# Performance work log

Measured on AMD Instinct MI355X. Metric: run time of the kernel, lower is better.

## Reference

```python
"""Hybrid backbone block for a diffusion / flow-matching generator over latent tokens.

Two trunk layers. Each layer: half-step SwiGLU FFN -> parallel token mixers (multi-scale pooling,
GQA with qk-RMSNorm and 2-D axial rotary, chunked spatial-gating MLP) merged by per-branch sigmoid
gates -> half-step SwiGLU FFN. Every sub-layer is pre-RMSNorm + adaLN (shift, scale, gate) from SiLU(c)
for latent tokens and from SiLU(c_ctx) for context tokens. Context tokens share the trunk weights and
form an un-noised prefix: they read only context tokens; latent tokens read all context keys in attention.

Inputs:  x (BATCH, SEQ, D_MODEL), c (BATCH, D_MODEL), ctx (BATCH, CTX_LEN, D_MODEL), c_ctx (D_MODEL,)
         plus per-layer weights stacked on a leading DEPTH axis.
Output:  (BATCH, SEQ, D_MODEL) latent stream after the final RMSNorm.
"""
import jax, jax.numpy as jnp
from jax import lax

D_MODEL = 1024
BATCH = 16
SEQ = 2048
DEPTH = 2

GRID_W = 64
CTX_LEN = 256
N_HEADS = 8
N_KV_HEADS = 2
HEAD_DIM = 64
ATTN_WIDTH = N_HEADS * HEAD_DIM
KV_WIDTH = N_KV_HEADS * HEAD_DIM
Q_BLOCK = 128
ROPE_THETA = 10000.0
POOL_WINDOWS = (2, 4, 8, 16)
POOL_GROUPS = 4
POOL_GROUP_DIM = 64
POOL_WIDTH = POOL_GROUPS * POOL_GROUP_DIM
SGU_GROUPS = 4
SGU_GROUP_DIM = 64
SGU_WIDTH = SGU_GROUPS * SGU_GROUP_DIM
CHUNK = 128
N_BRANCHES = 3
D_FF = 2816
EPS = 1e-6
N_MOD = 9
OFF_Q = 0
OFF_K = OFF_Q + ATTN_WIDTH
OFF_V = OFF_K + KV_WIDTH
OFF_POOL = OFF_V + KV_WIDTH
OFF_SGU = OFF_POOL + POOL_WIDTH
OFF_GATE = OFF_SGU + 2 * SGU_WIDTH
IN_COLS = OFF_GATE + N_BRANCHES * D_MODEL


def rms_norm(x, g):
    xf = x.astype(jnp.float32)
    y = xf * lax.rsqrt(jnp.mean(xf * xf, axis=-1, keepdims=True) + EPS)
    return (y * g.astype(jnp.float32)).astype(x.dtype)


def modulate(x, g, shift, scale):
    return rms_norm(x, g) * (1 + scale) + shift


def adaln(cond, w, b):
    mod = jax.nn.silu(cond) @ w + b
    return jnp.split(mod[..., None, :], N_MOD, axis=-1)


def swiglu(x, w13, w2):
    a, b = jnp.split(x @ w13, 2, axis=-1)
    return (jax.nn.silu(a) * b) @ w2


def split_cols(p):
    return (p[..., OFF_Q:OFF_K], p[..., OFF_K:OFF_V], p[..., OFF_V:OFF_POOL],
            p[..., OFF_POOL:OFF_SGU], p[..., OFF_SGU:OFF_GATE], p[..., OFF_GATE:IN_COLS])


def axial_rope_tables(L):
    rows = L // GRID_W
    row = jnp.broadcast_to(jnp.arange(rows, dtype=jnp.int32)[:, None], (rows, GRID_W)).reshape(-1)
    col = jnp.broadcast_to(jnp.arange(GRID_W, dtype=jnp.int32)[None, :], (rows, GRID_W)).reshape(-1)
    half = HEAD_DIM // 2
    inv_freq = ROPE_THETA ** (-jnp.arange(0, half, 2, dtype=jnp.float32) / half)
    ang = jnp.stack([row.astype(jnp.float32)[:, None] * inv_freq[None, :],
                     col.astype(jnp.float32)[:, None] * inv_freq[None, :]])
    return jnp.cos(ang), jnp.sin(ang)


def rope_1d(x, cos, sin):
    cos = cos.astype(x.dtype)[None, :, None, :]
    sin = sin.astype(x.dtype)[None, :, None, :]
    x1, x2 = jnp.split(x, 2, axis=-1)
    return jnp.concatenate([x1 * cos - x2 * sin, x2 * cos + x1 * sin], axis=-1)


def apply_axial_rope(x, cos, sin):
    xr, xc = jnp.split(x, 2, axis=-1)
    return jnp.concatenate([rope_1d(xr, cos[0], sin[0]), rope_1d(xc, cos[1], sin[1])], axis=-1)


def gqa_softmax(q, k, v):
    s = jnp.einsum('bqkgd,bskd->bkgqs', q, k).astype(jnp.float32) * (HEAD_DIM ** -0.5)
    p = jax.nn.softmax(s, axis=-1).astype(v.dtype)
    return jnp.einsum('bkgqs,bskd->bqkgd', p, v)


def latent_attention(q, k_lat, v_lat, k_ctx, v_ctx):
    B, L = q.shape[0], q.shape[1]
    G = N_HEADS // N_KV_HEADS
    k_all = jnp.concatenate([k_lat, k_ctx], axis=1)
    v_all = jnp.concatenate([v_lat, v_ctx], axis=1)
    nblk = L // Q_BLOCK
    qb = q.reshape(B, nblk, Q_BLOCK, N_KV_HEADS, G, HEAD_DIM).transpose(1, 0, 2, 3, 4, 5)
    out = lax.map(lambda qblk: gqa_softmax(qblk, k_all, v_all), qb)
    return out.transpose(1, 0, 2, 3, 4, 5).reshape(B, L, ATTN_WIDTH)


def context_attention(q, k, v):
    B, C = q.shape[0], q.shape[1]
    G = N_HEADS // N_KV_HEADS
    out = gqa_softmax(q.reshape(B, C, N_KV_HEADS, G, HEAD_DIM), k, v)
    return out.reshape(B, C, ATTN_WIDTH)


def pool_mix(x, w, scale):
    B, L = x.shape[0], x.shape[1]
    xg = x.reshape(B, L, POOL_GROUPS, POOL_GROUP_DIM)
    xf = xg.astype(jnp.float32)
    cs = jnp.concatenate([jnp.zeros((B, 1, POOL_GROUPS, POOL_GROUP_DIM), jnp.float32),
                          jnp.cumsum(xf, axis=1)], axis=1)
    t = jnp.arange(L, dtype=jnp.int32)
    means = []
    for gi, win in enumerate(POOL_WINDOWS):
        lo = jnp.clip(t - win // 2, 0, L)
        hi = jnp.clip(t + win // 2, 0, L)
        cnt = (hi - lo).astype(jnp.float32)[None, :, None]
        means.append((cs[:, hi, gi] - cs[:, lo, gi]) / cnt)
    pooled = (jnp.stack(means, axis=2) - xf).astype(x.dtype)
    y = jnp.einsum('blgc,gcd->blgd', pooled, w).reshape(B, L, POOL_WIDTH)
    return y * scale


def sgu_mix(uv, norm_g, w_s, b_s):
    B, L = uv.shape[0], uv.shape[1]
    u, v = jnp.split(jax.nn.gelu(uv), 2, axis=-1)
    v = rms_norm(v, norm_g)
    vc = v.reshape(B, L // CHUNK, CHUNK, SGU_GROUPS, SGU_GROUP_DIM)
    s = jnp.einsum('gts,bnsgc->bntgc', w_s, vc) + b_s.T[None, None, :, :, None]
    return u * s.reshape(B, L, SGU_WIDTH)


def merge_branches(pool_out, attn_out, sgu_out, gate_logits, w_br_pool, w_br_attn, w_br_sgu, w_out):
    g = jax.nn.sigmoid(gate_logits)
    merged = (g[..., :D_MODEL] * (pool_out @ w_br_pool)
              + g[..., D_MODEL:2 * D_MODEL] * (attn_out @ w_br_attn)
              + g[..., 2 * D_MODEL:] * (sgu_out @ w_br_sgu))
    return merged @ w_out


def setup_inputs(seed: int = 0) -> dict:
    key = jax.random.key(seed)
    ks = jax.random.split(key, 26)
    f32 = jnp.float32

    def nrm(k, shape, scale):
        return jax.random.normal(k, shape, f32) * scale

    def gain(k, shape):
        return 1.0 + 0.05 * jax.random.normal(k, shape, f32)

    D = D_MODEL
    return {
        'x': nrm(ks[0], (BATCH, SEQ, D), 1.0),
        'c': nrm(ks[1], (BATCH, D), 1.0),
        'ctx': nrm(ks[2], (BATCH, CTX_LEN, D), 1.0),
        'c_ctx': nrm(ks[3], (D,), 1.0),
        'w_ada': nrm(ks[4], (DEPTH, D, N_MOD * D), 0.5 * D ** -0.5),
        'b_ada': nrm(ks[5], (DEPTH, N_MOD * D), 0.02),
        'norm_ffn1': gain(ks[6], (DEPTH, D)),
        'ffn1_w13': nrm(ks[7], (DEPTH, D, 2 * D_FF), D ** -0.5),
        'ffn1_w2': nrm(ks[8], (DEPTH, D_FF, D), D_FF ** -0.5),
        'norm_mix': gain(ks[9], (DEPTH, D)),
        'w_in': nrm(ks[10], (DEPTH, D, IN_COLS), D ** -0.5),
        'q_norm': gain(ks[11], (DEPTH, HEAD_DIM)),
        'k_norm': gain(ks[12], (DEPTH, HEAD_DIM)),
        'pool_w': nrm(ks[13], (DEPTH, POOL_GROUPS, POOL_GROUP_DIM, POOL_GROUP_DIM), POOL_GROUP_DIM ** -0.5),
        'pool_scale': gain(ks[14], (DEPTH, POOL_WIDTH)),
        'sgu_norm': gain(ks[15], (DEPTH, SGU_WIDTH)),
        'sgu_w': nrm(ks[16], (DEPTH, SGU_GROUPS, CHUNK, CHUNK), CHUNK ** -0.5),
        'sgu_b': 1.0 + nrm(ks[17], (DEPTH, SGU_GROUPS, CHUNK), 0.02),
        'w_br_pool': nrm(ks[18], (DEPTH, POOL_WIDTH, D), POOL_WIDTH ** -0.5),
        'w_br_attn': nrm(ks[19], (DEPTH, ATTN_WIDTH, D), ATTN_WIDTH ** -0.5),
        'w_br_sgu': nrm(ks[20], (DEPTH, SGU_WIDTH, D), SGU_WIDTH ** -0.5),
        'w_out': nrm(ks[21], (DEPTH, D, D), D ** -0.5),
        'norm_ffn2': gain(ks[22], (DEPTH, D)),
        'ffn2_w13': nrm(ks[23], (DEPTH, D, 2 * D_FF), D ** -0.5),
        'ffn2_w2': nrm(ks[24], (DEPTH, D_FF, D), D_FF ** -0.5),
        'final_norm': gain(ks[25], (D,)),
    }


def reference(x, c, ctx, c_ctx, w_ada, b_ada, norm_ffn1, ffn1_w13, ffn1_w2, norm_mix, w_in,
              q_norm, k_norm, pool_w, pool_scale, sgu_norm, sgu_w, sgu_b, w_br_pool, w_br_attn,
              w_br_sgu, w_out, norm_ffn2, ffn2_w13, ffn2_w2, final_norm):
    B, L = x.shape[0], x.shape[1]
    C = ctx.shape[1]
    cos, sin = axial_rope_tables(L)
    h, hc = x, ctx
    for l in range(DEPTH):
        last = l == DEPTH - 1
        m = adaln(c, w_ada[l], b_ada[l])
        mc = adaln(c_ctx, w_ada[l], b_ada[l])

        h = h + 0.5 * m[2] * swiglu(modulate(h, norm_ffn1[l], m[0], m[1]), ffn1_w13[l], ffn1_w2[l])
        hc = hc + 0.5 * mc[2] * swiglu(modulate(hc, norm_ffn1[l], mc[0], mc[1]), ffn1_w13[l], ffn1_w2[l])

        hn = modulate(h, norm_mix[l], m[3], m[4])
        hnc = modulate(hc, norm_mix[l], mc[3], mc[4])
        q, k, v, pool_in, sgu_in, gate_logits = split_cols(hn @ w_in[l])
        q = apply_axial_rope(rms_norm(q.reshape(B, L, N_HEADS, HEAD_DIM), q_norm[l]), cos, sin)
        k = apply_axial_rope(rms_norm(k.reshape(B, L, N_KV_HEADS, HEAD_DIM), k_norm[l]), cos, sin)
        v = v.reshape(B, L, N_KV_HEADS, HEAD_DIM)
        if last:
            kv_c = hnc @ w_in[l][:, OFF_K:OFF_POOL]
            k_c, v_c = kv_c[..., :KV_WIDTH], kv_c[..., KV_WIDTH:]
        else:
            q_c, k_c, v_c, pool_c, sgu_c, gate_c = split_cols(hnc @ w_in[l])
        k_c = rms_norm(k_c.reshape(B, C, N_KV_HEADS, HEAD_DIM), k_norm[l])
        v_c = v_c.reshape(B, C, N_KV_HEADS, HEAD_DIM)

        attn = latent_attention(q, k, v, k_c, v_c)
        out = merge_branches(pool_mix(pool_in, pool_w[l], pool_scale[l]), attn,
                             sgu_mix(sgu_in, sgu_norm[l], sgu_w[l], sgu_b[l]), gate_logits,
                             w_br_pool[l], w_br_attn[l], w_br_sgu[l], w_out[l])
        h = h + m[5] * out

        if not last:
            q_c = rms_norm(q_c.reshape(B, C, N_HEADS, HEAD_DIM), q_norm[l])
            attn_c = context_attention(q_c, k_c, v_c)
            out_c = merge_branches(pool_mix(pool_c, pool_w[l], pool_scale[l]), attn_c,
                                   sgu_mix(sgu_c, sgu_norm[l], sgu_w[l], sgu_b[l]), gate_c,
                                   w_br_pool[l], w_br_attn[l], w_br_sgu[l], w_out[l])
            hc = hc + mc[5] * out_c
            hc = hc + 0.5 * mc[8] * swiglu(modulate(hc, norm_ffn2[l], mc[6], mc[7]), ffn2_w13[l], ffn2_w2[l])

        h = h + 0.5 * m[8] * swiglu(modulate(h, norm_ffn2[l], m[6], m[7]), ffn2_w13[l], ffn2_w2[l])
    return rms_norm(h, final_norm)
```

## Files before the change

kernel.hip:

```cpp
#include <hip/hip_runtime.h>
#include <hip/hip_cooperative_groups.h>
#include <cstdio>
#include <cstdint>
namespace cg = cooperative_groups;

#ifndef MK_ONE_LAUNCH
#define MK_ONE_LAUNCH 1
#endif

#define LAS __attribute__((address_space(3)))
typedef unsigned short bf16_t;
typedef short bf16x8 __attribute__((ext_vector_type(8)));
typedef float f32x4 __attribute__((ext_vector_type(4)));
typedef float f32x16 __attribute__((ext_vector_type(16)));
typedef unsigned u32x4 __attribute__((ext_vector_type(4)));
typedef unsigned u32x2 __attribute__((ext_vector_type(2)));
typedef float f32x2_t __attribute__((ext_vector_type(2)));
typedef __bf16 bf16x2_t __attribute__((ext_vector_type(2)));

constexpr int DM = 1024, NBATCH = 16, SEQ = 2048, CTXL = 256;
constexpr int TL = NBATCH * SEQ;
constexpr int TC = NBATCH * CTXL;
constexpr int TT = TL + TC;
constexpr int DFF = 2816, NIN = 4608, NPC = 1536, NGC = 3072, NMOD = 9 * DM;
constexpr int KVPOS = SEQ + CTXL;
constexpr float EPS = 1e-6f;
constexpr float QSCALE = 0.125f * 1.4426950408889634f;

constexpr size_t MiB = 1u << 20;
constexpr size_t al256(size_t x) { return (x + 255) & ~(size_t)255; }
constexpr size_t SZ_W13 = (size_t)2 * DFF * DM * 2, SZ_W2 = (size_t)DM * DFF * 2, SZ_WIN = (size_t)NIN * DM * 2, SZ_WSQ = (size_t)DM * DM * 2;
constexpr size_t WS_W13A = 0;
constexpr size_t WS_W2A = WS_W13A + SZ_W13;
constexpr size_t WS_WIN = WS_W2A + SZ_W2;
constexpr size_t WS_WCAT = WS_WIN + SZ_WIN;
constexpr size_t WS_WOUT = WS_WCAT + SZ_WSQ;
constexpr size_t WS_W13B = WS_WOUT + SZ_WSQ;
constexpr size_t WS_W2B = WS_W13B + SZ_W13;
constexpr size_t WS_SGUW = WS_W2B + SZ_W2;
constexpr size_t WS_MOD = al256(WS_SGUW + 4 * 128 * 128 * 2);
constexpr size_t WS_B13A = al256(WS_MOD + (size_t)2 * 17 * NMOD * 4);
constexpr size_t WS_BIN = al256(WS_B13A + (size_t)17 * 2 * DFF * 4);
constexpr size_t WS_B13B = al256(WS_BIN + (size_t)17 * NIN * 4);
constexpr size_t WS_SSQ = al256(WS_B13B + (size_t)17 * 2 * DFF * 4);
constexpr size_t WS_ROPE = al256(WS_SSQ + (size_t)7 * TT * 4);
constexpr size_t WS_HCTX = al256(WS_ROPE + (size_t)SEQ * 32 * 8);
constexpr size_t WS_AP = al256(WS_HCTX + (size_t)TC * DM * 4);
constexpr size_t WS_KB = al256(WS_AP + (size_t)TT * DM * 2);
constexpr size_t WS_VT = al256(WS_KB + (size_t)TT * 128 * 2);
constexpr size_t WS_P = al256(WS_VT + (size_t)NBATCH * 2 * 64 * KVPOS * 2);
constexpr size_t WS_G = al256(WS_P + (size_t)TT * NPC * 2);
constexpr size_t WS_CTL = al256(WS_G + (size_t)TT * NGC * 2);
constexpr size_t WS_END = WS_CTL + 4096;

constexpr int LDS_BYTES = 147456;
constexpr int NPHASES = 23;

__device__ __forceinline__ unsigned cvtpk(float lo, float hi) { f32x2_t v = {lo, hi}; bf16x2_t b = __builtin_convertvector(v, bf16x2_t); return __builtin_bit_cast(unsigned, b); }
__device__ __forceinline__ float bflo(unsigned u) { return __uint_as_float(u << 16); }
__device__ __forceinline__ float bfhi(unsigned u) { return __uint_as_float(u & 0xffff0000u); }
__device__ __forceinline__ float fexp(float x) { return __builtin_amdgcn_exp2f(x * 1.4426950408889634f); }
__device__ __forceinline__ float frcp(float x) { return __builtin_amdgcn_rcpf(x); }
__device__ __forceinline__ float sigm(float x) { return frcp(1.f + fexp(-x)); }
__device__ __forceinline__ float gelu_t(float x) { const float z = 0.7978845608028654f * (x + 0.044715f * x * x * x); return x * frcp(1.f + fexp(-2.f * z)); }
#define LDS_WAIT() asm volatile("s_waitcnt lgkmcnt(0)" ::: "memory")
__device__ __forceinline__ uintptr_t uni64(uintptr_t v) { const unsigned lo = __builtin_amdgcn_readfirstlane((unsigned)v), hi = __builtin_amdgcn_readfirstlane((unsigned)(v >> 32)); return ((uintptr_t)hi << 32) | lo; }

namespace pg8 {
constexpr int BM = 256, BK = 64, HALF = 128, HTB = HALF * BK * 2, STAGE_BYTES = 8 * HTB, NXCD = 8, WGM = 8;
__device__ __forceinline__ int lds_byte(int r, int c) { const int st = (r >> 4) * 2 + (c >> 5), rr = r & 15, cc = c & 31, ob = rr * 64 + cc * 2; return st * 1024 + (ob ^ (((ob >> 9) & 1) << 5)); }
__device__ __forceinline__ void stage_rc(int b, int& R, int& C) { const int st = b / 1024, sb = b % 1024, swz = sb ^ (((sb >> 9) & 1) << 5); R = (st >> 1) * 16 + swz / 64; C = (st & 1) * 32 + (swz % 64) / 2; }
__device__ __forceinline__ int perm32(int rho) { const int n = rho >> 4, i = rho & 15; return 8 * (i >> 2) + 4 * n + (i & 3); }

struct Unit { int pm, pn, k0, nt, tag; };

struct TileSched {
    int c, G, nM1, nN1, n1, pn0_1, n2, pm0_2, pn0_2, nb, ntk;
    __device__ __forceinline__ bool next(int i, Unit& u) const {
        int ti = i, br = 0;
        if (nb == 3) { ti = i / 3; br = i - ti * 3; }
        const int L = ti * G + c;
        if (L < n1) {
            int wgid; { const int q = n1 / NXCD, r = n1 % NXCD, xcd = L % NXCD, off = L / NXCD; wgid = (xcd < r ? xcd * (q + 1) : r * (q + 1) + (xcd - r) * q) + off; }
            const int nig = WGM * nN1, gid = wgid / nig, fm = gid * WGM, gsz = (nM1 - fm) < WGM ? (nM1 - fm) : WGM;
            u.pm = fm + ((wgid % nig) % gsz); u.pn = pn0_1 + (wgid % nig) / gsz;
        } else if (L - n1 < n2) { u.pm = pm0_2 + (L - n1); u.pn = pn0_2; }
        else return false;
        if (nb == 3) { u.k0 = br * 256 + (br >> 1) * 256; u.nt = 4 + 4 * (br & 1); }
        else { u.k0 = 0; u.nt = ntk; }
        u.tag = br;
        return true;
    }
};
__device__ __forceinline__ TileSched make_sched(int nM1, int nN1, int K) {
    TileSched s; s.c = blockIdx.x; s.G = gridDim.x; s.nM1 = nM1; s.nN1 = nN1; s.n1 = nM1 * nN1; s.pn0_1 = 0; s.n2 = 0; s.pm0_2 = 0; s.pn0_2 = 0; s.nb = 1;
    s.ntk = K / BK; return s;
}

__device__ __forceinline__ int unit_mb(const Unit& u) { return u.pm < 128 ? (u.pm >> 3) : 16; }

struct EpiSwiGLU {
    bf16_t* act; const float* bias; const float* ssq;
    __device__ __forceinline__ void operator()(const f32x4 (&acc)[2][2][4][2], const Unit& u, int wr, int wc, int fr, int fq) const {
        const int mb = unit_mb(u);
        const float* bp = bias + (size_t)mb * (2 * DFF) + u.pn * 256 + wc * 32 + 8 * fq;
        f32x4 ba[2], bb[2];
#pragma unroll
        for (int n = 0; n < 2; ++n) { ba[n] = *(const f32x4*)(bp + 4 * n); bb[n] = *(const f32x4*)(bp + 128 + 4 * n); }
        const int row0 = u.pm * 256 + wr * 64 + fr;
        bf16_t* op = act + (size_t)row0 * DFF + u.pn * 128 + wc * 32 + 8 * fq;
#pragma unroll
        for (int ai = 0; ai < 2; ++ai)
#pragma unroll
            for (int m = 0; m < 4; ++m) {
                const int ro = ai * 128 + m * 16;
                const float r = __builtin_amdgcn_rsqf(ssq[row0 + ro] * (1.f / DM) + EPS);
                f32x4 a0 = acc[ai][0][m][0] * r + ba[0], a1 = acc[ai][0][m][1] * r + ba[1], b0 = acc[ai][1][m][0] * r + bb[0], b1 = acc[ai][1][m][1] * r + bb[1];
                f32x4 o0, o1;
#pragma unroll
                for (int i = 0; i < 4; ++i) { o0[i] = a0[i] * b0[i] * sigm(a0[i]); o1[i] = a1[i] * b1[i] * sigm(a1[i]); }
                u32x4 w; w.x = cvtpk(o0[0], o0[1]); w.y = cvtpk(o0[2], o0[3]); w.z = cvtpk(o1[0], o1[1]); w.w = cvtpk(o1[2], o1[3]);
                *(u32x4*)(op + (size_t)ro * DFF) = w;
            }
    }
};
struct EpiIn {
    bf16_t* P; bf16_t* G; const float* bias; const float* ssq;
    __device__ __forceinline__ void operator()(const f32x4 (&acc)[2][2][4][2], const Unit& u, int wr, int wc, int fr, int fq) const {
        const int mb = unit_mb(u);
        const int colt = u.pn * 256, cw = wc * 32 + 8 * fq;
        const float* bp = bias + (size_t)mb * NIN + colt + cw;
        f32x4 bv[2][2];
#pragma unroll
        for (int bj = 0; bj < 2; ++bj)
#pragma unroll
            for (int n = 0; n < 2; ++n) bv[bj][n] = *(const f32x4*)(bp + bj * 128 + 4 * n);
        const int row0 = u.pm * 256 + wr * 64 + fr;
        const bool gate = u.pn >= 6;
        bf16_t* base = gate ? G + (size_t)row0 * NGC + (colt - NPC) + cw : P + (size_t)row0 * NPC + colt + cw;
        const size_t ld = gate ? NGC : NPC;
#pragma unroll
        for (int ai = 0; ai < 2; ++ai)
#pragma unroll
            for (int m = 0; m < 4; ++m) {
                const int ro = ai * 128 + m * 16;
                const float r = __builtin_amdgcn_rsqf(ssq[row0 + ro] * (1.f / DM) + EPS);
#pragma unroll
                for (int bj = 0; bj < 2; ++bj) {
                    f32x4 v0 = acc[ai][bj][m][0] * r + bv[bj][0], v1 = acc[ai][bj][m][1] * r + bv[bj][1];
                    if (gate) {
#pragma unroll
                        for (int i = 0; i < 4; ++i) { v0[i] = sigm(v0[i]); v1[i] = sigm(v1[i]); }
                    }
                    u32x4 w; w.x = cvtpk(v0[0], v0[1]); w.y = cvtpk(v0[2], v0[3]); w.z = cvtpk(v1[0], v1[1]); w.w = cvtpk(v1[2], v1[3]);
                    *(u32x4*)(base + (size_t)ro * ld + bj * 128) = w;
                }
            }
    }
};
struct EpiRes {
    uintptr_t hin_l, hin_cd, hout_l, hout_cd; const float* gate; float coef; const float* nrm; const float* scl; float* ssq; bf16_t* Ap;
    __device__ __forceinline__ void operator()(const f32x4 (&acc)[2][2][4][2], const Unit& u, int wr, int wc, int fr, int fq) const {
        const int mb = unit_mb(u);
        const bool lat = u.pm < 128;
        uintptr_t hin_l = this->hin_l, hin_cd = this->hin_cd, hout_l = this->hout_l, hout_cd = this->hout_cd; const float* gate = this->gate; float coef = this->coef;
        const float* nrm = this->nrm; const float* scl = this->scl; float* ssq = this->ssq; bf16_t* Ap = this->Ap;
        hin_l = uni64(hin_l); hin_cd = uni64(hin_cd); hout_l = uni64(hout_l); hout_cd = uni64(hout_cd); gate = (const float*)uni64((uintptr_t)gate); coef = __uint_as_float(__builtin_amdgcn_readfirstlane(__float_as_uint(coef)));
        nrm = (const float*)uni64((uintptr_t)nrm); scl = (const float*)uni64((uintptr_t)scl); ssq = (float*)uni64((uintptr_t)ssq); Ap = (bf16_t*)uni64((uintptr_t)Ap);
        const int col0 = u.pn * 256 + wc * 32 + 8 * fq, row0 = u.pm * 256 + wr * 64 + fr, rowl = lat ? row0 : row0 - TL;
        const float* hi = (const float*)(hin_l + (lat ? (uintptr_t)0 : hin_cd)) + (size_t)rowl * DM + col0;
        float* ho = (float*)(hout_l + (lat ? (uintptr_t)0 : hout_cd)) + (size_t)rowl * DM + col0;
        f32x4 gc[2][2], gs[2][2];
#pragma unroll
        for (int bj = 0; bj < 2; ++bj)
#pragma unroll
            for (int n = 0; n < 2; ++n) {
                gc[bj][n] = *(const f32x4*)(gate + (size_t)mb * NMOD + col0 + 128 * bj + 4 * n) * coef;
                if (Ap) gs[bj][n] = *(const f32x4*)(nrm + col0 + 128 * bj + 4 * n) * (*(const f32x4*)(scl + (size_t)mb * NMOD + col0 + 128 * bj + 4 * n) + 1.f);
                else gs[bj][n] = (f32x4){0.f, 0.f, 0.f, 0.f};
            }
#pragma unroll
        for (int ai = 0; ai < 2; ++ai)
#pragma unroll
            for (int m = 0; m < 4; ++m) {
                const int ro = ai * 128 + m * 16; const size_t off = (size_t)ro * DM;
                float ss = 0.f;
#pragma unroll
                for (int bj = 0; bj < 2; ++bj) {
                    f32x4 h0 = *(const f32x4*)(hi + off + 128 * bj), h1 = *(const f32x4*)(hi + off + 128 * bj + 4);
                    h0 += gc[bj][0] * acc[ai][bj][m][0]; h1 += gc[bj][1] * acc[ai][bj][m][1];
                    *(f32x4*)(ho + off + 128 * bj) = h0; *(f32x4*)(ho + off + 128 * bj + 4) = h1;
                    ss += (h0[0] * h0[0] + h0[1] * h0[1]) + (h0[2] * h0[2] + h0[3] * h0[3]) + (h1[0] * h1[0] + h1[1] * h1[1]) + (h1[2] * h1[2] + h1[3] * h1[3]);
                    if (Ap) { const f32x4 a0 = h0 * gs[bj][0], a1 = h1 * gs[bj][1];
                        u32x4 w; w.x = cvtpk(a0[0], a0[1]); w.y = cvtpk(a0[2], a0[3]); w.z = cvtpk(a1[0], a1[1]); w.w = cvtpk(a1[2], a1[3]);
                        *(u32x4*)(Ap + (size_t)(row0 + ro) * DM + col0 + 128 * bj) = w; }
                }
                ss += __shfl_xor(ss, 16); ss += __shfl_xor(ss, 32);
                if (fq == 0) atomicAdd(ssq + row0 + ro, ss);
            }
    }
};
struct EpiMerge {
    const bf16_t* G; bf16_t* Mg;
    __device__ __forceinline__ void operator()(const f32x4 (&acc)[2][2][4][2], const Unit& u, int wr, int wc, int fr, int fq) const {
        const int br = u.tag, col0 = u.pn * 256 + wc * 32 + 8 * fq, row0 = u.pm * 256 + wr * 64 + fr;
#pragma unroll
        for (int ai = 0; ai < 2; ++ai)
#pragma unroll
            for (int m = 0; m < 4; ++m) {
                const int row = row0 + ai * 128 + m * 16;
#pragma unroll
                for (int bj = 0; bj < 2; ++bj) {
                    const u32x4 g = *(const u32x4*)(G + (size_t)row * NGC + br * 1024 + col0 + 128 * bj);
                    const f32x4 c0 = acc[ai][bj][m][0], c1 = acc[ai][bj][m][1];
                    f32x4 v0, v1;
                    v0[0] = bflo(g.x) * c0[0]; v0[1] = bfhi(g.x) * c0[1]; v0[2] = bflo(g.y) * c0[2]; v0[3] = bfhi(g.y) * c0[3];
                    v1[0] = bflo(g.z) * c1[0]; v1[1] = bfhi(g.z) * c1[1]; v1[2] = bflo(g.w) * c1[2]; v1[3] = bfhi(g.w) * c1[3];
                    bf16_t* mp = Mg + (size_t)row * DM + col0 + 128 * bj;
                    if (br > 0) {
                        const unsigned long long p0 = __hip_atomic_load((const unsigned long long*)mp, __ATOMIC_RELAXED, __HIP_MEMORY_SCOPE_AGENT);
                        const unsigned long long p1 = __hip_atomic_load((const unsigned long long*)mp + 1, __ATOMIC_RELAXED, __HIP_MEMORY_SCOPE_AGENT);
                        const unsigned a = (unsigned)p0, b = (unsigned)(p0 >> 32), c = (unsigned)p1, d = (unsigned)(p1 >> 32);
                        v0[0] += bflo(a); v0[1] += bfhi(a); v0[2] += bflo(b); v0[3] += bfhi(b);
                        v1[0] += bflo(c); v1[1] += bfhi(c); v1[2] += bflo(d); v1[3] += bfhi(d);
                    }
                    u32x4 w; w.x = cvtpk(v0[0], v0[1]); w.y = cvtpk(v0[2], v0[3]); w.z = cvtpk(v1[0], v1[1]); w.w = cvtpk(v1[2], v1[3]);
                    *(u32x4*)mp = w;
                }
            }
    }
};

template <class Epi>
__device__ __forceinline__ void gemm_phase(const int tid, LAS unsigned char* lds, const bf16_t* Ab, int lda, const bf16_t* Bb, int ldb, const TileSched& S, const Epi& E) {
    const int wid = __builtin_amdgcn_readfirstlane(tid >> 6), lane = tid & 63, wr = wid >> 2, wc = wid & 3, fr = lane & 15, fq = lane >> 4;
    unsigned voffA[2], voffB[2];
#pragma unroll
    for (int i = 0; i < 2; ++i) { int R, C; stage_rc(tid * 16 + i * 8192, R, C); const int Rb = (R & ~31) + perm32(R & 31);
        voffA[i] = (unsigned)(R * lda + C) * 2u; voffB[i] = (unsigned)(Rb * ldb + C) * 2u; }
    const size_t kstep = (size_t)(BK * 2);
    const size_t hsA = (size_t)HALF * lda * 2, hsB = (size_t)HALF * ldb * 2;
    const unsigned ldsw = (unsigned)wid * 1024u;
    const int aoff = lds_byte(wr * 64 + fr, fq * 8), boff = lds_byte(wc * 32 + fr, fq * 8);
#define PG8_SA(b, h) (((b) * 2 + (h)) * HTB)
#define PG8_SB(b, h) ((4 + (b) * 2 + (h)) * HTB)
#define PG8_STAGE(bufoff, gbase, voff) do { _Pragma("unroll") for (int _i = 0; _i < 2; ++_i) \
        __builtin_amdgcn_global_load_lds((const unsigned*)((const char*)(gbase) + (voff)[_i]), (LAS unsigned*)(lds + (bufoff) + ldsw + _i * 8192), 16, 0, 0); } while (0)
#define PG8_LDA(dst, b, h) do { _Pragma("unroll") for (int m = 0; m < 4; ++m) _Pragma("unroll") for (int k = 0; k < 2; ++k) dst[m][k] = *(const LAS bf16x8*)(lds + PG8_SA(b, h) + aoff + m * 2048 + k * 1024); } while (0)
#define PG8_LDB(dst, b, h) do { _Pragma("unroll") for (int n = 0; n < 2; ++n) _Pragma("unroll") for (int k = 0; k < 2; ++k) dst[n][k] = *(const LAS bf16x8*)(lds + PG8_SB(b, h) + boff + n * 2048 + k * 1024); } while (0)
#define PG8_MMA(ai, bj, At, Bt) do { __builtin_amdgcn_s_setprio(1); _Pragma("unroll") for (int m = 0; m < 4; ++m) _Pragma("unroll") for (int n = 0; n < 2; ++n) _Pragma("unroll") for (int k = 0; k < 2; ++k) \
        acc[ai][bj][m][n] = __builtin_amdgcn_mfma_f32_16x16x32_bf16(Bt[n][k], At[m][k], acc[ai][bj][m][n], 0, 0, 0); __builtin_amdgcn_s_setprio(0); } while (0)
#define PG8_WAIT_V(n) asm volatile("s_waitcnt vmcnt(" #n ")" ::: "memory")
#define PG8_WAIT_L(n) asm volatile("s_waitcnt lgkmcnt(" #n ")" ::: "memory")
#define PG8_BAR __builtin_amdgcn_s_barrier()
#define PG8_SCHED __builtin_amdgcn_sched_barrier(0)
    Unit cur, nxt; int ui = 0;
    if (!S.next(0, cur)) return;
    f32x4 acc[2][2][4][2];
#pragma unroll
    for (int a = 0; a < 2; ++a)
#pragma unroll
        for (int b = 0; b < 2; ++b)
#pragma unroll
            for (int m = 0; m < 4; ++m)
#pragma unroll
                for (int n = 0; n < 2; ++n) acc[a][b][m][n] = (f32x4){0.f, 0.f, 0.f, 0.f};
    bf16x8 At[4][2], B0[2][2], B1[2][2];
    const char* cA = (const char*)Ab + (size_t)cur.pm * 2 * hsA + (size_t)cur.k0 * 2; const char* cB = (const char*)Bb + (size_t)cur.pn * 2 * hsB + (size_t)cur.k0 * 2;
    PG8_STAGE(PG8_SB(0, 0), cB, voffB); PG8_STAGE(PG8_SB(0, 1), cB + hsB, voffB); PG8_STAGE(PG8_SA(0, 0), cA, voffA); PG8_STAGE(PG8_SA(0, 1), cA + hsA, voffA);
    if (wr == 1) PG8_BAR;
    PG8_WAIT_V(2); PG8_BAR;
    PG8_STAGE(PG8_SB(1, 0), cB + kstep, voffB); PG8_STAGE(PG8_SA(1, 0), cA + kstep, voffA); PG8_STAGE(PG8_SB(1, 1), cB + hsB + kstep, voffB);
    PG8_WAIT_V(6); PG8_BAR;
    for (;;) {
        const bool has_next = S.next(ui + 1, nxt);
        const char* nA = has_next ? (const char*)Ab + (size_t)nxt.pm * 2 * hsA + (size_t)nxt.k0 * 2 : cA;
        const char* nB = has_next ? (const char*)Bb + (size_t)nxt.pn * 2 * hsB + (size_t)nxt.k0 * 2 : cB;
        const int nt = cur.nt;
        for (int t = 0; t < nt; t += 2) {
            const bool last = (t == nt - 2);
            const char* a1 = cA + (size_t)(t + 1) * kstep;
            const char* a2 = last ? nA : cA + (size_t)(t + 2) * kstep; const char* b2 = last ? nB : cB + (size_t)(t + 2) * kstep;
            const char* a3 = a2 + kstep; const char* b3 = b2 + kstep;
            PG8_LDB(B0, 0, 0); PG8_LDB(B1, 0, 1); PG8_SCHED; PG8_LDA(At, 0, 0); PG8_STAGE(PG8_SA(1, 1), a1 + hsA, voffA);
            PG8_WAIT_V(8); PG8_WAIT_L(0); PG8_BAR; PG8_MMA(0, 0, At, B0); PG8_MMA(0, 1, At, B1); PG8_BAR; PG8_SCHED;
            PG8_LDA(At, 0, 1); PG8_STAGE(PG8_SB(0, 0), b2, voffB); PG8_STAGE(PG8_SB(0, 1), b2 + hsB, voffB); PG8_STAGE(PG8_SA(0, 0), a2, voffA);
            PG8_WAIT_V(8); PG8_WAIT_L(0); PG8_BAR; PG8_MMA(1, 0, At, B0); PG8_MMA(1, 1, At, B1); PG8_BAR; PG8_SCHED;
            PG8_LDB(B0, 1, 0); PG8_LDB(B1, 1, 1); PG8_SCHED; PG8_LDA(At, 1, 0); PG8_STAGE(PG8_SA(0, 1), a2 + hsA, voffA);
            PG8_WAIT_V(8); PG8_WAIT_L(0); PG8_BAR; PG8_MMA(0, 0, At, B0); PG8_MMA(0, 1, At, B1); PG8_BAR; PG8_SCHED;
            PG8_LDA(At, 1, 1); PG8_STAGE(PG8_SB(1, 0), b3, voffB); PG8_STAGE(PG8_SB(1, 1), b3 + hsB, voffB); PG8_STAGE(PG8_SA(1, 0), a3, voffA);
            PG8_WAIT_V(8); PG8_WAIT_L(0); PG8_BAR; PG8_MMA(1, 0, At, B0); PG8_MMA(1, 1, At, B1); PG8_BAR; PG8_SCHED;
        }
        if (wr == 0) PG8_BAR;
        E(acc, cur, wr, wc, fr, fq);
        if (!has_next) break;
#pragma unroll
        for (int a = 0; a < 2; ++a)
#pragma unroll
            for (int b = 0; b < 2; ++b)
#pragma unroll
                for (int m = 0; m < 4; ++m)
#pragma unroll
                    for (int n = 0; n < 2; ++n) acc[a][b][m][n] = (f32x4){0.f, 0.f, 0.f, 0.f};
        cur = nxt; cA = nA; cB = nB; ++ui;
        if (wr == 1) PG8_BAR;
    }
    PG8_WAIT_V(0);
    PG8_BAR;
#undef PG8_SA
#undef PG8_SB
#undef PG8_STAGE
#undef PG8_LDA
#undef PG8_LDB
#undef PG8_MMA
#undef PG8_WAIT_V
#undef PG8_WAIT_L
#undef PG8_BAR
#undef PG8_SCHED
}
}

struct Args {
    const float* in[26];
    float* out; unsigned char* ws;
    int ph_lo, ph_hi;
};
enum { I_X = 0, I_C, I_CTX, I_CCTX, I_WADA, I_BADA, I_NFFN1, I_F1W13, I_F1W2, I_NMIX, I_WIN, I_QN, I_KN, I_POOLW, I_POOLS, I_SGUN, I_SGUW, I_SGUB,
       I_WBRP, I_WBRA, I_WBRS, I_WOUT, I_NFFN2, I_F2W13, I_F2W2, I_FNORM };

__device__ __forceinline__ float wave_sum(float v) {
#pragma unroll
    for (int o = 1; o < 64; o <<= 1) v += __shfl_xor(v, o);
    return v;
}

__device__ __forceinline__ void tr_item(const float* W, int N, bf16_t* WT, int ldt, int coloff, int mode13, float* scr, int item, int lane) {
    const int nblk = N / 32, kb = item / nblk, nb = item - kb * nblk, k0 = 64 * kb, n0 = 32 * nb;
#pragma unroll 8
    for (int i = 0; i < 32; ++i) { const int kk = 2 * i + (lane >> 5); scr[kk * 33 + (lane & 31)] = W[(size_t)(k0 + kk) * N + n0 + (lane & 31)]; }
    LDS_WAIT();
    int r0 = n0;
    if (mode13) { const int s = n0 / DFF, rem = n0 - s * DFF, t = rem >> 7, j = rem & 127; r0 = 256 * t + 128 * s + j; }
    const int c = lane & 7;
#pragma unroll
    for (int j = 0; j < 4; ++j) { const int n = (lane >> 3) + 8 * j; const float* s = scr + (8 * c) * 33 + n;
        u32x4 o; o.x = cvtpk(s[0 * 33], s[1 * 33]); o.y = cvtpk(s[2 * 33], s[3 * 33]); o.z = cvtpk(s[4 * 33], s[5 * 33]); o.w = cvtpk(s[6 * 33], s[7 * 33]);
        *(u32x4*)(WT + (size_t)(r0 + n) * ldt + coloff + k0 + 8 * c) = o; }
    LDS_WAIT();
}

__device__ __forceinline__ void convert_weights(const int tid, const Args& a, int l, unsigned char* lds) {
    const int lane = tid & 63, wave = tid >> 6;
    float* scr = (float*)(lds + wave * 8704);
    const int gw = blockIdx.x * 8 + wave, NGW = gridDim.x * 8;
    unsigned char* ws = a.ws;
    constexpr int I13 = (DM / 64) * (2 * DFF / 32), I2 = (DFF / 64) * (DM / 32), IIN = (DM / 64) * (NIN / 32), IOUT = (DM / 64) * (DM / 32), IBA = (512 / 64) * (DM / 32), IBS = (256 / 64) * (DM / 32);
    constexpr int NITEMS = 2 * I13 + 2 * I2 + IIN + IOUT + IBA + IBS;
    for (int it = gw; it < NITEMS; it += NGW) {
        int r = it; const float* W; int N; bf16_t* WT; int ldt = DM, coloff = 0, m13 = 0;
        if (r < 2 * I13) { const bool second = r >= I13; r -= second ? I13 : 0; W = a.in[second ? I_F2W13 : I_F1W13] + (size_t)l * DM * 2 * DFF; N = 2 * DFF; WT = (bf16_t*)(ws + (second ? WS_W13B : WS_W13A)); m13 = 1; }
        else if (r < 2 * I13 + 2 * I2) { r -= 2 * I13; const bool second = r >= I2; r -= second ? I2 : 0; W = a.in[second ? I_F2W2 : I_F1W2] + (size_t)l * DFF * DM; N = DM; WT = (bf16_t*)(ws + (second ? WS_W2B : WS_W2A)); ldt = DFF; }
        else if (r < 2 * I13 + 2 * I2 + IIN) { r -= 2 * I13 + 2 * I2; W = a.in[I_WIN] + (size_t)l * DM * NIN; N = NIN; WT = (bf16_t*)(ws + WS_WIN); }
        else if (r < 2 * I13 + 2 * I2 + IIN + IOUT) { r -= 2 * I13 + 2 * I2 + IIN; W = a.in[I_WOUT] + (size_t)l * DM * DM; N = DM; WT = (bf16_t*)(ws + WS_WOUT); }
        else if (r < 2 * I13 + 2 * I2 + IIN + IOUT + IBA) { r -= 2 * I13 + 2 * I2 + IIN + IOUT; W = a.in[I_WBRA] + (size_t)l * 512 * DM; N = DM; WT = (bf16_t*)(ws + WS_WCAT); coloff = 256; }
        else { r -= 2 * I13 + 2 * I2 + IIN + IOUT + IBA; W = a.in[I_WBRS] + (size_t)l * 256 * DM; N = DM; WT = (bf16_t*)(ws + WS_WCAT); coloff = 768; }
        tr_item(W, N, WT, ldt, coloff, m13, scr, r, lane);
    }
    {
        const float* pw = a.in[I_POOLW] + (size_t)l * 4 * 64 * 64; const float* ps = a.in[I_POOLS] + (size_t)l * 256; const float* wb = a.in[I_WBRP] + (size_t)l * 256 * DM;
        bf16_t* wcat = (bf16_t*)(ws + WS_WCAT);
        for (int it = blockIdx.x * 512 + tid; it < 1024 * 32; it += gridDim.x * 512) {
            const int n = it & 1023, kg = it >> 10, g = kg >> 3, c0 = (kg & 7) * 8;
            float s[8];
#pragma unroll
            for (int i = 0; i < 8; ++i) s[i] = 0.f;
            for (int d = 0; d < 64; ++d) {
                const float wv = wb[(size_t)(g * 64 + d) * DM + n] * ps[g * 64 + d];
#pragma unroll
                for (int i = 0; i < 8; ++i) s[i] += pw[(g * 64 + c0 + i) * 64 + d] * wv;
            }
            u32x4 o; o.x = cvtpk(s[0], s[1]); o.y = cvtpk(s[2], s[3]); o.z = cvtpk(s[4], s[5]); o.w = cvtpk(s[6], s[7]);
            *(u32x4*)(wcat + (size_t)n * DM + kg * 8) = o;
        }
    }
    {
        const float* sw = a.in[I_SGUW] + (size_t)l * 4 * 128 * 128; unsigned* dst = (unsigned*)(ws + WS_SGUW);
        for (int it = blockIdx.x * 512 + tid; it < 4 * 128 * 64; it += gridDim.x * 512) dst[it] = cvtpk(sw[2 * it], sw[2 * it + 1]);
    }
}

__device__ __forceinline__ void compute_biases(const int tid, const Args& a, int l, unsigned char* lds) {
    const int lane = tid & 63, wave = tid >> 6;
    float* sh = (float*)lds;
    const float* modl = (const float*)(a.ws + WS_MOD) + (size_t)l * 17 * NMOD;
    const int gw = blockIdx.x * 8 + wave, NGW = gridDim.x * 8;
    for (int j = 0; j < 3; ++j) {
        __syncthreads();
        for (int i = tid; i < 17 * DM; i += 512) sh[i] = modl[(size_t)(i >> 10) * NMOD + (3 * j) * DM + (i & 1023)];
        __syncthreads();
        const bf16_t* Wt = (const bf16_t*)(a.ws + (j == 0 ? WS_W13A : (j == 1 ? WS_WIN : WS_W13B)));
        float* bo = (float*)(a.ws + (j == 0 ? WS_B13A : (j == 1 ? WS_BIN : WS_B13B)));
        const int N = (j == 1) ? NIN : 2 * DFF;
        for (int n = gw; n < N; n += NGW) {
            float w[16];
#pragma unroll
            for (int c = 0; c < 4; ++c) { const u32x2 v = *(const u32x2*)(Wt + (size_t)n * DM + c * 256 + lane * 4); w[4 * c] = bflo(v.x); w[4 * c + 1] = bfhi(v.x); w[4 * c + 2] = bflo(v.y); w[4 * c + 3] = bfhi(v.y); }
            float mine = 0.f;
#pragma unroll 1
            for (int mb = 0; mb < 17; ++mb) {
                float p = 0.f;
#pragma unroll
                for (int c = 0; c < 4; ++c) { const f32x4 s = *(const f32x4*)(sh + mb * DM + c * 256 + lane * 4); p += w[4 * c] * s[0] + w[4 * c + 1] * s[1] + w[4 * c + 2] * s[2] + w[4 * c + 3] * s[3]; }
                p = wave_sum(p);
                if (lane == mb) mine = p;
            }
            if (lane < 17) bo[(size_t)lane * N + n] = mine;
        }
    }
}

__device__ __forceinline__ void post_phase(const int tid, const Args& a, int l, unsigned char* lds) {
    const int lane = tid & 63, wave = tid >> 6;
    unsigned char* ws = a.ws;
    const bf16_t* P = (const bf16_t*)(ws + WS_P);
    bf16_t* Bcat = (bf16_t*)(ws + WS_AP); bf16_t* kbuf = (bf16_t*)(ws + WS_KB); bf16_t* Vt = (bf16_t*)(ws + WS_VT);
    const float* rope = (const float*)(ws + WS_ROPE);
    const float* qn = a.in[I_QN] + l * 64; const float* kn = a.in[I_KN] + l * 64;
    for (int ch = blockIdx.x; ch < 288; ch += gridDim.x) {
        const bool lat = ch < 256;
        const int b = lat ? (ch >> 4) : ((ch - 256) >> 1), t0 = lat ? (ch & 15) * 128 : ((ch - 256) & 1) * 128, L = lat ? SEQ : CTXL;
        const int Rb = lat ? b * SEQ : TL + b * CTXL, R0 = Rb + t0;
        const bool full = lat || (l == 0);
        {
            const int nh = full ? 10 : 2, hbase = full ? 0 : 8;
            for (int it = tid; it < 128 * nh * 8; it += 512) {
                const int l8 = it & 7, hr = it >> 3, tok = hr / nh, hh = hbase + (hr - tok * nh);
                const int R = R0 + tok; const bool isq = hh < 8;
                const bf16_t* src = P + (size_t)R * NPC + (isq ? hh * 64 : 512 + (hh - 8) * 64) + l8 * 8;
                const u32x4 raw = *(const u32x4*)src;
                float x[8] = {bflo(raw.x), bfhi(raw.x), bflo(raw.y), bfhi(raw.y), bflo(raw.z), bfhi(raw.z), bflo(raw.w), bfhi(raw.w)};
                float ss = 0.f;
#pragma unroll
                for (int i = 0; i < 8; ++i) ss += x[i] * x[i];
                ss += __shfl_xor(ss, 1); ss += __shfl_xor(ss, 2); ss += __shfl_xor(ss, 4);
                const float rinv = __builtin_amdgcn_rsqf(ss * (1.f / 64.f) + EPS);
                const float* gn = (isq ? qn : kn) + l8 * 8;
                float y[8], o[8];
#pragma unroll
                for (int i = 0; i < 8; ++i) y[i] = x[i] * rinv * gn[i];
                const int t = t0 + tok;
                const int half = l8 >> 2, second = (l8 >> 1) & 1, fi0 = (l8 & 1) * 8;
#pragma unroll
                for (int i = 0; i < 8; ++i) {
                    const float partner = __shfl_xor(y[i], 2);
                    if (lat) { const f32x2_t cs = *(const f32x2_t*)(rope + ((size_t)t * 32 + half * 16 + fi0 + i) * 2);
                        o[i] = second ? (y[i] * cs.x + partner * cs.y) : (y[i] * cs.x - partner * cs.y); }
                    else o[i] = y[i];
                }
                const float sc = isq ? QSCALE : 1.f;
                u32x4 w; w.x = cvtpk(o[0] * sc, o[1] * sc); w.y = cvtpk(o[2] * sc, o[3] * sc); w.z = cvtpk(o[4] * sc, o[5] * sc); w.w = cvtpk(o[6] * sc, o[7] * sc);
                bf16_t* dst = isq ? Bcat + (size_t)R * DM + 256 + hh * 64 + l8 * 8 : kbuf + (size_t)R * 128 + (hh - 8) * 64 + l8 * 8;
                *(u32x4*)dst = w;
            }
        }
        {
            bf16_t* vs = (bf16_t*)lds;
            for (int it = tid; it < 128 * 16; it += 512) { const int tok = it >> 4, c = it & 15;
                *(u32x4*)(vs + tok * 136 + c * 8) = *(const u32x4*)(P + (size_t)(R0 + tok) * NPC + 640 + c * 8); }
            __syncthreads();
            const int posbase = lat ? t0 : SEQ + t0;
            for (int it = tid; it < 128 * 16; it += 512) { const int vr = it & 127, pg = it >> 7;
                unsigned short e[8];
#pragma unroll
                for (int i = 0; i < 8; ++i) { const int p = pg * 8 + i; const int kap = (p & ~12) | ((p & 4) << 1) | ((p & 8) >> 1); e[i] = vs[kap * 136 + vr]; }
                u32x4 w; w.x = e[0] | ((unsigned)e[1] << 16); w.y = e[2] | ((unsigned)e[3] << 16); w.z = e[4] | ((unsigned)e[5] << 16); w.w = e[6] | ((unsigned)e[7] << 16);
                *(u32x4*)(Vt + ((size_t)(b * 2 + (vr >> 6)) * 64 + (vr & 63)) * KVPOS + posbase + pg * 8) = w; }
            __syncthreads();
        }
        if (full) {
            {
                unsigned* xs = (unsigned*)lds;
                for (int it = tid; it < 144 * 32; it += 512) { const int rr = it >> 5, c = it & 31; const int s = t0 - 8 + rr;
                    u32x4 v = (u32x4){0u, 0u, 0u, 0u};
                    if (s >= 0 && s < L) v = *(const u32x4*)(P + (size_t)(Rb + s) * NPC + 768 + c * 8);
                    *(u32x4*)(xs + rr * 128 + c * 4) = v; }
                __syncthreads();
                const int cp = tid & 127, tg = tid >> 7, hw = 1 << (cp >> 5);
                for (int tt = tg * 32; tt < tg * 32 + 32; ++tt) {
                    const int t = t0 + tt; const int lo = (t - hw) < 0 ? 0 : (t - hw), hi = (t + hw) > L ? L : (t + hw);
                    float s0 = 0.f, s1 = 0.f;
                    for (int s = lo; s < hi; ++s) { const unsigned v = xs[(s - t0 + 8) * 128 + cp]; s0 += bflo(v); s1 += bfhi(v); }
                    const float ic = 1.f / (float)(hi - lo); const unsigned xv = xs[(tt + 8) * 128 + cp];
                    *(unsigned*)(Bcat + (size_t)(R0 + tt) * DM + 2 * cp) = cvtpk(s0 * ic - bflo(xv), s1 * ic - bfhi(xv));
                }
                __syncthreads();
            }
            {
                bf16_t* vT = (bf16_t*)lds;
                bf16_t* Ws = (bf16_t*)(lds + 69632);
                const float* sn = a.in[I_SGUN] + l * 256;
                for (int it = tid; it < 128 * 32; it += 512) { const int l32 = it & 31, tok = it >> 5;
                    const u32x4 raw = *(const u32x4*)(P + (size_t)(R0 + tok) * NPC + 1280 + l32 * 8);
                    float x[8] = {bflo(raw.x), bfhi(raw.x), bflo(raw.y), bfhi(raw.y), bflo(raw.z), bfhi(raw.z), bflo(raw.w), bfhi(raw.w)};
                    float ss = 0.f;
#pragma unroll
                    for (int i = 0; i < 8; ++i) { x[i] = gelu_t(x[i]); ss += x[i] * x[i]; }
                    ss += __shfl_xor(ss, 1); ss += __shfl_xor(ss, 2); ss += __shfl_xor(ss, 4); ss += __shfl_xor(ss, 8); ss += __shfl_xor(ss, 16);
                    const float rinv = __builtin_amdgcn_rsqf(ss * (1.f / 256.f) + EPS);
#pragma unroll
                    for (int i = 0; i < 8; i += 2) { const unsigned pk = cvtpk(x[i] * rinv * sn[l32 * 8 + i], x[i + 1] * rinv * sn[l32 * 8 + i + 1]);
                        vT[(l32 * 8 + i) * 136 + tok] = (bf16_t)(pk & 0xffffu); vT[(l32 * 8 + i + 1) * 136 + tok] = (bf16_t)(pk >> 16); }
                }
                const int q32 = lane & 31, hi = lane >> 5, cblk = wave & 1, tblk = wave >> 1;
                const float* sb = a.in[I_SGUB] + (size_t)l * 4 * 128;
                for (int g = 0; g < 4; ++g) {
                    __syncthreads();
                    const bf16_t* wsrc = (const bf16_t*)(ws + WS_SGUW) + g * 128 * 128;
                    for (int it = tid; it < 128 * 16; it += 512) { const int r = it >> 4, c = it & 15; *(u32x4*)(Ws + r * 136 + c * 8) = *(const u32x4*)(wsrc + r * 128 + c * 8); }
                    __syncthreads();
                    f32x16 acc;
#pragma unroll
                    for (int r = 0; r < 16; ++r) acc[r] = 0.f;
#pragma unroll
                    for (int ks = 0; ks < 8; ++ks) {
                        const bf16x8 af = *(const bf16x8*)(vT + (g * 64 + cblk * 32 + q32) * 136 + ks * 16 + hi * 8);
                        const bf16x8 bf = *(const bf16x8*)(Ws + (tblk * 32 + q32) * 136 + ks * 16 + hi * 8);
                        acc = __builtin_amdgcn_mfma_f32_32x32x16_bf16(af, bf, acc, 0, 0, 0);
                    }
                    const int tok = tblk * 32 + q32, R = R0 + tok; const float bias = sb[g * 128 + tok];
#pragma unroll
                    for (int rg = 0; rg < 4; ++rg) {
                        const int c4 = g * 64 + cblk * 32 + 8 * rg + 4 * hi;
                        const u32x2 ur = *(const u32x2*)(P + (size_t)R * NPC + 1024 + c4);
                        const float u0 = gelu_t(bflo(ur.x)), u1 = gelu_t(bfhi(ur.x)), u2 = gelu_t(bflo(ur.y)), u3 = gelu_t(bfhi(ur.y));
                        u32x2 w; w.x = cvtpk(u0 * (acc[4 * rg] + bias), u1 * (acc[4 * rg + 1] + bias)); w.y = cvtpk(u2 * (acc[4 * rg + 2] + bias), u3 * (acc[4 * rg + 3] + bias));
                        *(u32x2*)(Bcat + (size_t)R * DM + 768 + c4) = w;
                    }
                }
                __syncthreads();
            }
        }
    }
}

__device__ __forceinline__ void attn_phase(const int tid, const Args& a, int l, unsigned char* lds) {
    const int lane = tid & 63, w = tid >> 6, q32 = lane & 31, hi = lane >> 5;
    bf16_t* Bcat = (bf16_t*)(a.ws + WS_AP); const bf16_t* kbuf = (const bf16_t*)(a.ws + WS_KB); const bf16_t* Vt = (const bf16_t*)(a.ws + WS_VT);
    const int G = gridDim.x, c = blockIdx.x;
    const int per = (1024 + G - 1) / G;
    const int nlat = (c * per >= 1024) ? 0 : ((c + 1) * per > 1024 ? 1024 - c * per : per);
    const int nctx = (l == 0) ? ((128 - c + G - 1) / G > 0 && c < 128 ? (128 - c + G - 1) / G : 0) : 0;
    const int kr = tid >> 3, kc = tid & 7;
    for (int ui = 0; ui < nlat + nctx; ++ui) {
        int b, kvh, qrow0, jt0, NT;
        if (ui < nlat) { const int u = c * per + ui; const int bk = u >> 5, qb = u & 31; b = bk >> 1; kvh = bk & 1; qrow0 = b * SEQ + qb * 64; jt0 = 0; NT = 36; }
        else { const int u = c + (ui - nlat) * G; const int bk = u >> 2, qb = u & 3; b = bk >> 1; kvh = bk & 1; qrow0 = TL + b * CTXL + qb * 64; jt0 = 32; NT = 4; }
        const int head = kvh * 4 + (w >> 1); const int myrow = qrow0 + 32 * (w & 1) + q32;
        bf16_t* qp = Bcat + (size_t)myrow * DM + 256 + head * 64;
        bf16x8 qf[4];
#pragma unroll
        for (int ds = 0; ds < 4; ++ds) qf[ds] = *(const bf16x8*)(qp + 16 * ds + hi * 8);
        const bf16_t* vsrc = Vt + ((size_t)(b * 2 + kvh) * 64 + kr) * KVPOS + kc * 8;
#define KSRC(jt) (kbuf + (size_t)(((jt) < 32 ? b * SEQ + 64 * (jt) : TL + b * CTXL + 64 * ((jt) - 32)) + kr) * 128 + kvh * 64 + kc * 8)
        u32x4 kreg = *(const u32x4*)KSRC(jt0), vreg = *(const u32x4*)(vsrc + 64 * jt0);
        *(u32x4*)(lds + kr * 144 + kc * 16) = kreg; *(u32x4*)(lds + 18432 + kr * 144 + kc * 16) = vreg;
        __syncthreads();
        f32x16 o0, o1;
#pragma unroll
        for (int r = 0; r < 16; ++r) { o0[r] = 0.f; o1[r] = 0.f; }
        float mrun = -1e30f, lrun = 0.f;
        for (int j = 0; j < NT; ++j) {
            if (j + 1 < NT) { kreg = *(const u32x4*)KSRC(jt0 + j + 1); vreg = *(const u32x4*)(vsrc + 64 * (jt0 + j + 1)); }
            const unsigned char* Kb = lds + (j & 1) * 9216; const unsigned char* Vb = lds + 18432 + (j & 1) * 9216;
            f32x16 p0, p1;
#pragma unroll
            for (int r = 0; r < 16; ++r) { p0[r] = 0.f; p1[r] = 0.f; }
#pragma unroll
            for (int ds = 0; ds < 4; ++ds) {
                const bf16x8 k0 = *(const bf16x8*)(Kb + q32 * 144 + ds * 32 + hi * 16);
                const bf16x8 k1 = *(const bf16x8*)(Kb + (32 + q32) * 144 + ds * 32 + hi * 16);
                p0 = __builtin_amdgcn_mfma_f32_32x32x16_bf16(k0, qf[ds], p0, 0, 0, 0);
                p1 = __builtin_amdgcn_mfma_f32_32x32x16_bf16(k1, qf[ds], p1, 0, 0, 0);
            }
            float mx = fmaxf(p0[0], p1[0]);
#pragma unroll
            for (int r = 1; r < 16; ++r) mx = fmaxf(mx, fmaxf(p0[r], p1[r]));
            mx = fmaxf(mx, __shfl_xor(mx, 32));
            const float mnew = fmaxf(mrun, mx); const float alpha = __builtin_amdgcn_exp2f(mrun - mnew); mrun = mnew;
            float ls = 0.f;
#pragma unroll
            for (int r = 0; r < 16; ++r) { p0[r] = __builtin_amdgcn_exp2f(p0[r] - mnew); p1[r] = __builtin_amdgcn_exp2f(p1[r] - mnew); ls += p0[r] + p1[r]; }
            lrun = lrun * alpha + ls;
#pragma unroll
            for (int r = 0; r < 16; ++r) { o0[r] *= alpha; o1[r] *= alpha; }
            u32x4 pw[4];
            pw[0] = (u32x4){cvtpk(p0[0], p0[1]), cvtpk(p0[2], p0[3]), cvtpk(p0[4], p0[5]), cvtpk(p0[6], p0[7])};
            pw[1] = (u32x4){cvtpk(p0[8], p0[9]), cvtpk(p0[10], p0[11]), cvtpk(p0[12], p0[13]), cvtpk(p0[14], p0[15])};
            pw[2] = (u32x4){cvtpk(p1[0], p1[1]), cvtpk(p1[2], p1[3]), cvtpk(p1[4], p1[5]), cvtpk(p1[6], p1[7])};
            pw[3] = (u32x4){cvtpk(p1[8], p1[9]), cvtpk(p1[10], p1[11]), cvtpk(p1[12], p1[13]), cvtpk(p1[14], p1[15])};
#pragma unroll
            for (int s = 0; s < 4; ++s) {
                const bf16x8 v0 = *(const bf16x8*)(Vb + q32 * 144 + s * 32 + hi * 16);
                const bf16x8 v1 = *(const bf16x8*)(Vb + (32 + q32) * 144 + s * 32 + hi * 16);
                const bf16x8 pa = __builtin_bit_cast(bf16x8, pw[s]);
                o0 = __builtin_amdgcn_mfma_f32_32x32x16_bf16(v0, pa, o0, 0, 0, 0);
                o1 = __builtin_amdgcn_mfma_f32_32x32x16_bf16(v1, pa, o1, 0, 0, 0);
            }
            if (j + 1 < NT) { unsigned char* Kn = lds + ((j + 1) & 1) * 9216; *(u32x4*)(Kn + kr * 144 + kc * 16) = kreg; *(u32x4*)(Kn + 18432 + kr * 144 + kc * 16) = vreg; }
            __syncthreads();
        }
#undef KSRC
        lrun += __shfl_xor(lrun, 32);
        const float inv = 1.f / lrun;
#pragma unroll
        for (int rg = 0; rg < 4; ++rg) {
            u32x2 w0; w0.x = cvtpk(o0[4 * rg] * inv, o0[4 * rg + 1] * inv); w0.y = cvtpk(o0[4 * rg + 2] * inv, o0[4 * rg + 3] * inv);
            u32x2 w1; w1.x = cvtpk(o1[4 * rg] * inv, o1[4 * rg + 1] * inv); w1.y = cvtpk(o1[4 * rg + 2] * inv, o1[4 * rg + 3] * inv);
            *(u32x2*)(qp + 8 * rg + 4 * hi) = w0; *(u32x2*)(qp + 32 + 8 * rg + 4 * hi) = w1;
        }
    }
}

__global__ void __launch_bounds__(512, 2) fwd_megakernel(Args a) {
    extern __shared__ __attribute__((aligned(16))) unsigned char lds[];
    cg::grid_group grid = cg::this_grid();
    unsigned char* ws = a.ws;
    float* modraw = (float*)(ws + WS_MOD);
    float* ssq = (float*)(ws + WS_SSQ);
    bf16_t* Ap = (bf16_t*)(ws + WS_AP);
    float* hctx = (float*)(ws + WS_HCTX);
    LAS unsigned char* ldsl = (LAS unsigned char*)lds;

    for (int ph = a.ph_lo; ph < a.ph_hi; ++ph) {
        int tid = threadIdx.x; asm volatile("" : "+v"(tid));
        const int lane = tid & 63, wave = tid >> 6;
        if (ph == 0 || ph == 11) {
          if (ph == 0) {
            for (int i = blockIdx.x * 512 + tid; i < 6 * TT; i += gridDim.x * 512) ssq[TT + i] = 0.f;
            {
                float* rope = (float*)(ws + WS_ROPE);
                for (int i = blockIdx.x * 512 + tid; i < SEQ * 32; i += gridDim.x * 512) {
                    const int t = i >> 5, j = i & 31, fi = j & 15; const float pos = (float)((j < 16) ? (t >> 6) : (t & 63));
                    const float invf = __builtin_amdgcn_exp2f(-(float)fi * (13.287712379549449f / 16.f));
                    const float ang = pos * invf;
                    rope[2 * i] = __cosf(ang); rope[2 * i + 1] = __sinf(ang);
                }
            }
            {
                float* sc = (float*)lds;
                float* red = (float*)(lds + 69632);
                for (int i = tid; i < 17 * DM; i += 512) { const int mb = i >> 10, k = i & 1023; const float cv = mb < 16 ? a.in[I_C][mb * DM + k] : a.in[I_CCTX][k]; sc[i] = cv * sigm(cv); }
                __syncthreads();
                for (int item = blockIdx.x; item < 288; item += gridDim.x) {
                    const int l = item / 144, n0 = (item - l * 144) * 64;
                    const float* wp = a.in[I_WADA] + ((size_t)l * DM + wave * 128) * NMOD + n0 + lane;
                    float acc[17];
#pragma unroll
                    for (int mb = 0; mb < 17; ++mb) acc[mb] = 0.f;
#pragma unroll 4
                    for (int k = 0; k < 128; ++k) { const float wv = wp[(size_t)k * NMOD];
#pragma unroll
                        for (int mb = 0; mb < 17; ++mb) acc[mb] += sc[mb * DM + wave * 128 + k] * wv; }
#pragma unroll
                    for (int mb = 0; mb < 17; ++mb) red[(wave * 17 + mb) * 64 + lane] = acc[mb];
                    __syncthreads();
                    for (int i = tid; i < 17 * 64; i += 512) { const int mb = i >> 6, col = i & 63; float s = a.in[I_BADA][l * NMOD + n0 + col];
#pragma unroll
                        for (int w8 = 0; w8 < 8; ++w8) s += red[(w8 * 17 + mb) * 64 + col];
                        modraw[((size_t)l * 17 + mb) * NMOD + n0 + col] = s; }
                    __syncthreads();
                }
            }
            __syncthreads();
          }
            convert_weights(tid, a, ph == 0 ? 0 : 1, lds);
        } else if (ph == 1 || ph == 12) {
            const int l = ph == 1 ? 0 : 1;
            compute_biases(tid, a, l, lds);
            if (l == 0) {
                const float* nrm = a.in[I_NFFN1]; const int gw = blockIdx.x * 8 + wave, NGW = gridDim.x * 8;
                for (int R = gw; R < TT; R += NGW) {
                    const float* xr = R < TL ? a.in[I_X] + (size_t)R * DM : a.in[I_CTX] + (size_t)(R - TL) * DM;
                    const int mb = R < TL ? (R >> 11) : 16; const float* scl = modraw + (size_t)mb * NMOD + DM;
                    float ss = 0.f;
#pragma unroll
                    for (int c4 = 0; c4 < 4; ++c4) { const int col = c4 * 256 + lane * 4; const f32x4 v = *(const f32x4*)(xr + col);
                        ss += (v[0] * v[0] + v[1] * v[1]) + (v[2] * v[2] + v[3] * v[3]);
                        const f32x4 g = *(const f32x4*)(nrm + col) * (*(const f32x4*)(scl + col) + 1.f), y = v * g;
                        u32x2 w; w.x = cvtpk(y[0], y[1]); w.y = cvtpk(y[2], y[3]); *(u32x2*)(Ap + (size_t)R * DM + col) = w; }
                    ss = wave_sum(ss);
                    if (lane == 0) ssq[R] = ss;
                }
            }
        } else if (ph == 22) {
            const float* fn = a.in[I_FNORM]; const int gw = blockIdx.x * 8 + wave, NGW = gridDim.x * 8;
            for (int R = gw; R < TL; R += NGW) {
                const float r = __builtin_amdgcn_rsqf(ssq[(size_t)6 * TT + R] * (1.f / DM) + EPS);
                float* orow = a.out + (size_t)R * DM;
#pragma unroll
                for (int c4 = 0; c4 < 4; ++c4) { const int col = c4 * 256 + lane * 4; const f32x4 v = *(const f32x4*)(orow + col) * r * *(const f32x4*)(fn + col); *(f32x4*)(orow + col) = v; }
            }
        } else {
            const int l = ph < 11 ? 0 : 1, sp = ph < 11 ? ph - 2 : ph - 13;
            const float* modl = modraw + (size_t)l * 17 * NMOD;
            const int nMall = TT / 256, nMlat = TL / 256;
            const float* hin_l = (l == 0 && sp <= 1) ? a.in[I_X] : a.out; const float* hin_c = (l == 0 && sp <= 1) ? a.in[I_CTX] : hctx;
            if (sp == 0 || sp == 7) {
                const bool f1 = sp == 0; const int nM = (f1 || l == 0) ? nMall : nMlat;
                pg8::TileSched S = pg8::make_sched(nM, 2 * DFF / 256, DM);
                pg8::EpiSwiGLU E{(bf16_t*)(ws + WS_G), (const float*)(ws + (f1 ? WS_B13A : WS_B13B)), ssq + (size_t)(3 * l + (f1 ? 0 : 2)) * TT};
                pg8::gemm_phase(tid, ldsl, Ap, DM, (const bf16_t*)(ws + (f1 ? WS_W13A : WS_W13B)), DM, S, E);
            } else if (sp == 1 || sp == 8 || sp == 6) {
                const int nM = (sp == 1 || l == 0) ? nMall : nMlat;
                const int j = sp == 1 ? 0 : (sp == 6 ? 1 : 2);
                const bool lastg = (l == 1 && sp == 8);
                const int ln = (sp == 8) ? l + 1 : l, jn = (sp == 8) ? 0 : j + 1;
                const float* nrm = lastg ? nullptr : (jn == 0 ? a.in[I_NFFN1] : (jn == 1 ? a.in[I_NMIX] : a.in[I_NFFN2])) + (size_t)ln * DM;
                const float* scl = lastg ? nullptr : modraw + (size_t)ln * 17 * NMOD + (3 * jn + 1) * DM;
                float* ssqn = ssq + (size_t)(3 * l + j + 1) * TT;
                pg8::EpiRes E{(uintptr_t)hin_l, (uintptr_t)hin_c - (uintptr_t)hin_l, (uintptr_t)a.out, (uintptr_t)hctx - (uintptr_t)a.out, modl + (3 * j + 2) * DM, sp == 6 ? 1.0f : 0.5f, nrm, scl, ssqn, lastg ? nullptr : Ap};
                const bool wo = sp == 6; const int Kd = wo ? DM : DFF;
                pg8::TileSched S = pg8::make_sched(nM, DM / 256, Kd);
                pg8::gemm_phase(tid, ldsl, (const bf16_t*)(ws + (wo ? WS_P : WS_G)), Kd, (const bf16_t*)(ws + (wo ? WS_WOUT : (sp == 1 ? WS_W2A : WS_W2B))), Kd, S, E);
            } else if (sp == 2) {
                pg8::TileSched S = pg8::make_sched(l == 0 ? nMall : nMlat, NIN / 256, DM);
                if (l == 1) { S.n2 = TC / 256; S.pm0_2 = nMlat; S.pn0_2 = 2; }
                pg8::EpiIn E{(bf16_t*)(ws + WS_P), (bf16_t*)(ws + WS_G), (const float*)(ws + WS_BIN), ssq + (size_t)(3 * l + 1) * TT};
                pg8::gemm_phase(tid, ldsl, Ap, DM, (const bf16_t*)(ws + WS_WIN), DM, S, E);
            } else if (sp == 3) {
                post_phase(tid, a, l, lds);
            } else if (sp == 4) {
                attn_phase(tid, a, l, lds);
            } else if (sp == 5) {
                pg8::TileSched S = pg8::make_sched(l == 0 ? nMall : nMlat, DM / 256, DM);
                S.nb = 3;
                pg8::EpiMerge E{(const bf16_t*)(ws + WS_G), (bf16_t*)(ws + WS_P)};
                pg8::gemm_phase(tid, ldsl, Ap, DM, (const bf16_t*)(ws + WS_WCAT), DM, S, E);
            }
        }
        if (ph + 1 < a.ph_hi) {
            asm volatile("s_waitcnt vmcnt(0) lgkmcnt(0)" ::: "memory");
            __syncthreads();
            if (ph == a.ph_lo) { if (threadIdx.x == 0) __builtin_amdgcn_fence(__ATOMIC_RELEASE, "agent"); grid.sync(); if (threadIdx.x == 0) __builtin_amdgcn_fence(__ATOMIC_ACQUIRE, "agent"); }
            else if (threadIdx.x == 0) {
                unsigned* ctr = (unsigned*)(ws + WS_CTL);
                __builtin_amdgcn_fence(__ATOMIC_RELEASE, "agent");
                __hip_atomic_fetch_add(ctr, 1u, __ATOMIC_RELAXED, __HIP_MEMORY_SCOPE_AGENT);
                const unsigned target = (unsigned)(ph - a.ph_lo) * gridDim.x;
                while (__hip_atomic_load(ctr, __ATOMIC_RELAXED, __HIP_MEMORY_SCOPE_AGENT) < target) __builtin_amdgcn_s_sleep(2);
                __builtin_amdgcn_fence(__ATOMIC_ACQUIRE, "agent");
            }
            asm volatile("s_waitcnt vmcnt(0)" ::: "memory");
            __syncthreads();
        }
    }
}

extern "C" void kernel_launch(void* const* d_in, const int* in_sizes, int n_in, void* d_out, int out_size, void* d_ws, size_t ws_size, hipStream_t stream) {
    static int grid = 0;
    if (grid == 0) {
        if (n_in != 26 || out_size != TL * DM || ws_size < WS_END) { fprintf(stderr, "kernel_launch: unexpected shapes (n_in %d out %d ws %zu need %zu)\n", n_in, out_size, ws_size, (size_t)WS_END); grid = -1; return; }
        int dev = 0, cus = 0, per_cu = 0;
        if (hipGetDevice(&dev) != hipSuccess || hipDeviceGetAttribute(&cus, hipDeviceAttributeMultiprocessorCount, dev) != hipSuccess) { grid = -1; return; }
        if (hipFuncSetAttribute((const void*)fwd_megakernel, hipFuncAttributeMaxDynamicSharedMemorySize, LDS_BYTES) != hipSuccess) { fprintf(stderr, "kernel_launch: hipFuncSetAttribute failed\n"); grid = -1; return; }
        if (hipOccupancyMaxActiveBlocksPerMultiprocessor(&per_cu, (const void*)fwd_megakernel, 512, LDS_BYTES) != hipSuccess || per_cu < 1) per_cu = 1;
        (void)hipGetLastError();
        grid = cus * per_cu;
    }
    if (grid < 0) return;
    Args a{};
    for (int i = 0; i < 26; ++i) a.in[i] = (const float*)d_in[i];
    a.out = (float*)d_out; a.ws = (unsigned char*)d_ws;
#if MK_ONE_LAUNCH
    a.ph_lo = 0; a.ph_hi = NPHASES;
    if (hipMemsetAsync((char*)d_ws + WS_CTL, 0, 4096, stream) != hipSuccess) { fprintf(stderr, "memset failed\n"); return; }
    void* args[] = {&a};
    hipError_t e = hipLaunchCooperativeKernel((const void*)fwd_megakernel, dim3(grid), dim3(512), args, LDS_BYTES, stream);
    if (e != hipSuccess) fprintf(stderr, "cooperative launch failed: %s (grid %d)\n", hipGetErrorString(e), grid);
#else
    for (int ph = 0; ph < NPHASES; ++ph) {
        a.ph_lo = ph; a.ph_hi = ph + 1;
        hipLaunchKernelGGL(fwd_megakernel, dim3(grid), dim3(512), LDS_BYTES, stream, a);
    }
#endif
}
```

Before: 5.524 ms.

## Add stream-K for down-projection GEMMs, split post-phase work items, double-row attention

The FFN down-projection GEMMs now use a stream-K schedule: leftover tiles are split along K across blocks, partials go through workspace slots, and completion flags gate the fixup. The post-attention phase is restructured into independent SGU, pool, V-transpose and QK work items so the grid balances better, and attention now processes two 32-row sub-blocks per wave. It also adds compile-time profiling hooks (REPEAT_MASK dry runs, EXTRA_BAR) and a larger unroll in the adaLN projection. Stream-K adds flag spinning and extra global traffic for partial sums, and reuses the WS_P buffer as slot storage.

```diff
diff --git a/kernel.hip b/kernel.hip
--- a/kernel.hip
+++ b/kernel.hip
@@ -4,6 +4,12 @@
 #include <cstdint>
 namespace cg = cooperative_groups;
 
+#ifndef REPEAT_MASK
+#define REPEAT_MASK 0
+#endif
+#ifndef EXTRA_BAR
+#define EXTRA_BAR 0
+#endif
 #ifndef MK_ONE_LAUNCH
 #define MK_ONE_LAUNCH 1
 #endif
@@ -51,7 +57,7 @@
 constexpr size_t WS_P = al256(WS_VT + (size_t)NBATCH * 2 * 64 * KVPOS * 2);
 constexpr size_t WS_G = al256(WS_P + (size_t)TT * NPC * 2);
 constexpr size_t WS_CTL = al256(WS_G + (size_t)TT * NGC * 2);
-constexpr size_t WS_END = WS_CTL + 4096;
+constexpr size_t WS_END = WS_CTL + 16384;
 
 constexpr int LDS_BYTES = 147456;
 constexpr int NPHASES = 23;
@@ -72,29 +78,49 @@
 __device__ __forceinline__ void stage_rc(int b, int& R, int& C) { const int st = b / 1024, sb = b % 1024, swz = sb ^ (((sb >> 9) & 1) << 5); R = (st >> 1) * 16 + swz / 64; C = (st & 1) * 32 + (swz % 64) / 2; }
 __device__ __forceinline__ int perm32(int rho) { const int n = rho >> 4, i = rho & 15; return 8 * (i >> 2) + 4 * n + (i & 3); }
 
-struct Unit { int pm, pn, k0, nt, tag; };
+struct Unit { int pm, pn, k0, nt, tag, te; };
 
 struct TileSched {
     int c, G, nM1, nN1, n1, pn0_1, n2, pm0_2, pn0_2, nb, ntk;
+    int sk, P, R, s, e, ttot; float* slots; unsigned* flags; unsigned epoch;
+    __device__ __forceinline__ void map_tile(int L, Unit& u) const {
+        int wgid; { const int q = n1 / NXCD, r = n1 % NXCD, xcd = L % NXCD, off = L / NXCD; wgid = (xcd < r ? xcd * (q + 1) : r * (q + 1) + (xcd - r) * q) + off; }
+        const int nig = WGM * nN1, gid = wgid / nig, fm = gid * WGM, gsz = (nM1 - fm) < WGM ? (nM1 - fm) : WGM;
+        u.pm = fm + ((wgid % nig) % gsz); u.pn = pn0_1 + (wgid % nig) / gsz;
+    }
     __device__ __forceinline__ bool next(int i, Unit& u) const {
+        if (sk) {
+            if (i < R) { map_tile(i * G + c, u); u.k0 = 0; u.nt = ntk; u.tag = 0; u.te = 0; return true; }
+            const int T = s / P + (i - R), base = T * P;
+            const int p0 = (i == R) ? s - base : 0; int p1 = e - base; if (p1 > P) p1 = P;
+            if (p1 <= p0) return false;
+            map_tile(R * G + T, u);
+            u.k0 = p0 * 128; u.nt = 2 * (p1 - p0); u.tag = (p0 > 0) ? 1 : (p1 < P ? 2 : 0); u.te = base + P;
+            return true;
+        }
         int ti = i, br = 0;
         if (nb == 3) { ti = i / 3; br = i - ti * 3; }
         const int L = ti * G + c;
         if (L < n1) {
-            int wgid; { const int q = n1 / NXCD, r = n1 % NXCD, xcd = L % NXCD, off = L / NXCD; wgid = (xcd < r ? xcd * (q + 1) : r * (q + 1) + (xcd - r) * q) + off; }
-            const int nig = WGM * nN1, gid = wgid / nig, fm = gid * WGM, gsz = (nM1 - fm) < WGM ? (nM1 - fm) : WGM;
-            u.pm = fm + ((wgid % nig) % gsz); u.pn = pn0_1 + (wgid % nig) / gsz;
+            map_tile(L, u);
         } else if (L - n1 < n2) { u.pm = pm0_2 + (L - n1); u.pn = pn0_2; }
         else return false;
         if (nb == 3) { u.k0 = br * 256 + (br >> 1) * 256; u.nt = 4 + 4 * (br & 1); }
         else { u.k0 = 0; u.nt = ntk; }
-        u.tag = br;
+        u.tag = (nb == 3) ? br : 0; u.te = 0;
         return true;
     }
 };
 __device__ __forceinline__ TileSched make_sched(int nM1, int nN1, int K) {
     TileSched s; s.c = blockIdx.x; s.G = gridDim.x; s.nM1 = nM1; s.nN1 = nN1; s.n1 = nM1 * nN1; s.pn0_1 = 0; s.n2 = 0; s.pm0_2 = 0; s.pn0_2 = 0; s.nb = 1;
-    s.ntk = K / BK; return s;
+    s.ntk = K / BK; s.sk = 0; s.P = 1; s.R = 0; s.s = 0; s.e = 0; s.ttot = 0; s.slots = nullptr; s.flags = nullptr; s.epoch = 0; return s;
+}
+__device__ __forceinline__ TileSched make_streamk(int nM1, int nN1, int K, float* slots, unsigned* flags, unsigned epoch) {
+    TileSched s = make_sched(nM1, nN1, K);
+    s.sk = 1; s.P = K / (2 * BK); s.R = s.n1 / s.G; s.ttot = (s.n1 - s.R * s.G) * s.P;
+    s.s = (int)((long long)s.c * s.ttot / s.G); s.e = (int)((long long)(s.c + 1) * s.ttot / s.G);
+    s.slots = slots; s.flags = flags; s.epoch = epoch;
+    return s;
 }
 
 __device__ __forceinline__ int unit_mb(const Unit& u) { return u.pm < 128 ? (u.pm >> 3) : 16; }
@@ -159,7 +185,7 @@
     }
 };
 struct EpiRes {
-    uintptr_t hin_l, hin_cd, hout_l, hout_cd; const float* gate; float coef; const float* nrm; const float* scl; float* ssq; bf16_t* Ap;
+    uintptr_t hin_l, hin_cd, hout_l, hout_cd; const float* gate; float coef; const float* nrm; const float* scl; float* ssq; bf16_t* Ap; int dry;
     __device__ __forceinline__ void operator()(const f32x4 (&acc)[2][2][4][2], const Unit& u, int wr, int wc, int fr, int fq) const {
         const int mb = unit_mb(u);
         const bool lat = u.pm < 128;
@@ -175,7 +201,7 @@
         for (int bj = 0; bj < 2; ++bj)
 #pragma unroll
             for (int n = 0; n < 2; ++n) {
-                gc[bj][n] = *(const f32x4*)(gate + (size_t)mb * NMOD + col0 + 128 * bj + 4 * n) * coef;
+                gc[bj][n] = *(const f32x4*)(gate + (size_t)mb * NMOD + col0 + 128 * bj + 4 * n) * (dry ? 0.f : coef);
                 if (Ap) gs[bj][n] = *(const f32x4*)(nrm + col0 + 128 * bj + 4 * n) * (*(const f32x4*)(scl + (size_t)mb * NMOD + col0 + 128 * bj + 4 * n) + 1.f);
                 else gs[bj][n] = (f32x4){0.f, 0.f, 0.f, 0.f};
             }
@@ -196,7 +222,7 @@
                         *(u32x4*)(Ap + (size_t)(row0 + ro) * DM + col0 + 128 * bj) = w; }
                 }
                 ss += __shfl_xor(ss, 16); ss += __shfl_xor(ss, 32);
-                if (fq == 0) atomicAdd(ssq + row0 + ro, ss);
+                if (fq == 0) atomicAdd(ssq + row0 + ro, dry ? 0.f : ss);
             }
     }
 };
@@ -292,7 +318,47 @@
             PG8_WAIT_V(8); PG8_WAIT_L(0); PG8_BAR; PG8_MMA(1, 0, At, B0); PG8_MMA(1, 1, At, B1); PG8_BAR; PG8_SCHED;
         }
         if (wr == 0) PG8_BAR;
-        E(acc, cur, wr, wc, fr, fq);
+        if (S.sk && (cur.tag & 2)) {
+            for (int j = S.c + 1; j < S.G; ++j) {
+                const int sj = (int)((long long)j * S.ttot / S.G); if (sj >= cur.te) break;
+                const int ej = (int)((long long)(j + 1) * S.ttot / S.G); if (ej == sj) continue;
+                unsigned* fl = S.flags + j * 8 + wid;
+                if (lane == 0) { while (__hip_atomic_load(fl, __ATOMIC_RELAXED, __HIP_MEMORY_SCOPE_AGENT) != S.epoch) __builtin_amdgcn_s_sleep(1); }
+                asm volatile("" ::: "memory");
+                const unsigned long long* sp = (const unsigned long long*)(S.slots + (size_t)j * 65536 + wid * 8192) + lane; asm volatile("" : "+v"(sp));
+#pragma unroll
+                for (int a = 0; a < 2; ++a)
+#pragma unroll
+                    for (int b = 0; b < 2; ++b)
+#pragma unroll
+                        for (int m = 0; m < 4; ++m) {
+#pragma unroll
+                            for (int n = 0; n < 2; ++n) {
+                                const unsigned long long v0 = __hip_atomic_load(sp, __ATOMIC_RELAXED, __HIP_MEMORY_SCOPE_AGENT), v1 = __hip_atomic_load(sp + 64, __ATOMIC_RELAXED, __HIP_MEMORY_SCOPE_AGENT);
+                                acc[a][b][m][n][0] += __uint_as_float((unsigned)v0); acc[a][b][m][n][1] += __uint_as_float((unsigned)(v0 >> 32));
+                                acc[a][b][m][n][2] += __uint_as_float((unsigned)v1); acc[a][b][m][n][3] += __uint_as_float((unsigned)(v1 >> 32));
+                                sp += 128; }
+                            if (m & 1) asm volatile("" : "+v"(sp) :: "memory");
+                        }
+            }
+        }
+        if (S.sk && (cur.tag & 1)) {
+            unsigned long long* sp = (unsigned long long*)(S.slots + (size_t)S.c * 65536 + wid * 8192) + lane; asm volatile("" : "+v"(sp));
+#pragma unroll
+            for (int a = 0; a < 2; ++a)
+#pragma unroll
+                for (int b = 0; b < 2; ++b)
+#pragma unroll
+                    for (int m = 0; m < 4; ++m)
+#pragma unroll
+                        for (int n = 0; n < 2; ++n) {
+                            const f32x4 v = acc[a][b][m][n];
+                            __hip_atomic_store(sp, (unsigned long long)__float_as_uint(v[0]) | ((unsigned long long)__float_as_uint(v[1]) << 32), __ATOMIC_RELAXED, __HIP_MEMORY_SCOPE_AGENT);
+                            __hip_atomic_store(sp + 64, (unsigned long long)__float_as_uint(v[2]) | ((unsigned long long)__float_as_uint(v[3]) << 32), __ATOMIC_RELAXED, __HIP_MEMORY_SCOPE_AGENT);
+                            sp += 128; asm volatile("" : "+v"(sp)); }
+            asm volatile("s_waitcnt vmcnt(0)" ::: "memory");
+            if (lane == 0) __hip_atomic_store(S.flags + S.c * 8 + wid, S.epoch, __ATOMIC_RELAXED, __HIP_MEMORY_SCOPE_AGENT);
+        } else E(acc, cur, wr, wc, fr, fq);
         if (!has_next) break;
 #pragma unroll
         for (int a = 0; a < 2; ++a)
@@ -426,61 +492,70 @@
     bf16_t* Bcat = (bf16_t*)(ws + WS_AP); bf16_t* kbuf = (bf16_t*)(ws + WS_KB); bf16_t* Vt = (bf16_t*)(ws + WS_VT);
     const float* rope = (const float*)(ws + WS_ROPE);
     const float* qn = a.in[I_QN] + l * 64; const float* kn = a.in[I_KN] + l * 64;
-    for (int ch = blockIdx.x; ch < 288; ch += gridDim.x) {
-        const bool lat = ch < 256;
-        const int b = lat ? (ch >> 4) : ((ch - 256) >> 1), t0 = lat ? (ch & 15) * 128 : ((ch - 256) & 1) * 128, L = lat ? SEQ : CTXL;
-        const int Rb = lat ? b * SEQ : TL + b * CTXL, R0 = Rb + t0;
-        const bool full = lat || (l == 0);
-        {
-            const int nh = full ? 10 : 2, hbase = full ? 0 : 8;
-            for (int it = tid; it < 128 * nh * 8; it += 512) {
-                const int l8 = it & 7, hr = it >> 3, tok = hr / nh, hh = hbase + (hr - tok * nh);
-                const int R = R0 + tok; const bool isq = hh < 8;
-                const bf16_t* src = P + (size_t)R * NPC + (isq ? hh * 64 : 512 + (hh - 8) * 64) + l8 * 8;
-                const u32x4 raw = *(const u32x4*)src;
-                float x[8] = {bflo(raw.x), bfhi(raw.x), bflo(raw.y), bfhi(raw.y), bflo(raw.z), bfhi(raw.z), bflo(raw.w), bfhi(raw.w)};
-                float ss = 0.f;
-#pragma unroll
-                for (int i = 0; i < 8; ++i) ss += x[i] * x[i];
-                ss += __shfl_xor(ss, 1); ss += __shfl_xor(ss, 2); ss += __shfl_xor(ss, 4);
-                const float rinv = __builtin_amdgcn_rsqf(ss * (1.f / 64.f) + EPS);
-                const float* gn = (isq ? qn : kn) + l8 * 8;
-                float y[8], o[8];
-#pragma unroll
-                for (int i = 0; i < 8; ++i) y[i] = x[i] * rinv * gn[i];
-                const int t = t0 + tok;
-                const int half = l8 >> 2, second = (l8 >> 1) & 1, fi0 = (l8 & 1) * 8;
-#pragma unroll
-                for (int i = 0; i < 8; ++i) {
-                    const float partner = __shfl_xor(y[i], 2);
-                    if (lat) { const f32x2_t cs = *(const f32x2_t*)(rope + ((size_t)t * 32 + half * 16 + fi0 + i) * 2);
-                        o[i] = second ? (y[i] * cs.x + partner * cs.y) : (y[i] * cs.x - partner * cs.y); }
-                    else o[i] = y[i];
-                }
-                const float sc = isq ? QSCALE : 1.f;
-                u32x4 w; w.x = cvtpk(o[0] * sc, o[1] * sc); w.y = cvtpk(o[2] * sc, o[3] * sc); w.z = cvtpk(o[4] * sc, o[5] * sc); w.w = cvtpk(o[6] * sc, o[7] * sc);
-                bf16_t* dst = isq ? Bcat + (size_t)R * DM + 256 + hh * 64 + l8 * 8 : kbuf + (size_t)R * 128 + (hh - 8) * 64 + l8 * 8;
-                *(u32x4*)dst = w;
-            }
-        }
-        {
-            bf16_t* vs = (bf16_t*)lds;
-            for (int it = tid; it < 128 * 16; it += 512) { const int tok = it >> 4, c = it & 15;
-                *(u32x4*)(vs + tok * 136 + c * 8) = *(const u32x4*)(P + (size_t)(R0 + tok) * NPC + 640 + c * 8); }
-            __syncthreads();
-            const int posbase = lat ? t0 : SEQ + t0;
-            for (int it = tid; it < 128 * 16; it += 512) { const int vr = it & 127, pg = it >> 7;
-                unsigned short e[8];
-#pragma unroll
-                for (int i = 0; i < 8; ++i) { const int p = pg * 8 + i; const int kap = (p & ~12) | ((p & 4) << 1) | ((p & 8) >> 1); e[i] = vs[kap * 136 + vr]; }
-                u32x4 w; w.x = e[0] | ((unsigned)e[1] << 16); w.y = e[2] | ((unsigned)e[3] << 16); w.z = e[4] | ((unsigned)e[5] << 16); w.w = e[6] | ((unsigned)e[7] << 16);
-                *(u32x4*)(Vt + ((size_t)(b * 2 + (vr >> 6)) * 64 + (vr & 63)) * KVPOS + posbase + pg * 8) = w; }
-            __syncthreads();
-        }
-        if (full) {
-            {
+    const int nchf = (l == 0) ? 288 : 256;
+    const int nSGU = nchf * 2, nPOOL = nchf, nV = 288, nQK = TT / 64, total = nSGU + nPOOL + nV + nQK;
+    for (int it = blockIdx.x; it < total; it += gridDim.x) {
+        if (it < nSGU + nPOOL + nV) {
+            const int ch = it < nSGU ? (it >> 1) : (it < nSGU + nPOOL ? it - nSGU : it - nSGU - nPOOL);
+            const bool lat = ch < 256;
+            const int b = lat ? (ch >> 4) : ((ch - 256) >> 1), t0 = lat ? (ch & 15) * 128 : ((ch - 256) & 1) * 128, L = lat ? SEQ : CTXL;
+            const int Rb = lat ? b * SEQ : TL + b * CTXL, R0 = Rb + t0;
+            if (it < nSGU) {
+                const int gp = it & 1;
+                bf16_t* vT = (bf16_t*)lds;
+                bf16_t* Ws = (bf16_t*)(lds + 34816);
+                const float* sn = a.in[I_SGUN] + l * 256;
+                {
+                    const bf16_t* wsrc = (const bf16_t*)(ws + WS_SGUW) + gp * 2 * 128 * 128;
+#pragma unroll 4
+                    for (int i2 = tid; i2 < 2 * 128 * 16; i2 += 512) { const int r = i2 >> 4, c = i2 & 15; *(u32x4*)(Ws + r * 136 + c * 8) = *(const u32x4*)(wsrc + r * 128 + c * 8); }
+                }
+#pragma unroll 2
+                for (int i2 = tid; i2 < 128 * 32; i2 += 512) { const int l32 = i2 & 31, tok = i2 >> 5;
+                    const u32x4 raw = *(const u32x4*)(P + (size_t)(R0 + tok) * NPC + 1280 + l32 * 8);
+                    float x[8] = {bflo(raw.x), bfhi(raw.x), bflo(raw.y), bfhi(raw.y), bflo(raw.z), bfhi(raw.z), bflo(raw.w), bfhi(raw.w)};
+                    float ss = 0.f;
+#pragma unroll
+                    for (int i = 0; i < 8; ++i) { x[i] = gelu_t(x[i]); ss += x[i] * x[i]; }
+                    ss += __shfl_xor(ss, 1); ss += __shfl_xor(ss, 2); ss += __shfl_xor(ss, 4); ss += __shfl_xor(ss, 8); ss += __shfl_xor(ss, 16);
+                    const float rinv = __builtin_amdgcn_rsqf(ss * (1.f / 256.f) + EPS);
+                    if ((l32 >> 4) == gp) { const int cl = (l32 & 15) * 8;
+#pragma unroll
+                        for (int i = 0; i < 8; i += 2) { const unsigned pk = cvtpk(x[i] * rinv * sn[l32 * 8 + i], x[i + 1] * rinv * sn[l32 * 8 + i + 1]);
+                            vT[(cl + i) * 136 + tok] = (bf16_t)(pk & 0xffffu); vT[(cl + i + 1) * 136 + tok] = (bf16_t)(pk >> 16); } }
+                }
+                __syncthreads();
+                const int q32 = lane & 31, hi = lane >> 5, cblk = wave & 1, tblk = wave >> 1;
+                const float* sb = a.in[I_SGUB] + (size_t)l * 4 * 128;
+                const int tok = tblk * 32 + q32, R = R0 + tok;
+#pragma unroll
+                for (int g2 = 0; g2 < 2; ++g2) {
+                    const int g = gp * 2 + g2;
+                    u32x2 ur[4];
+#pragma unroll
+                    for (int rg = 0; rg < 4; ++rg) ur[rg] = *(const u32x2*)(P + (size_t)R * NPC + 1024 + g * 64 + cblk * 32 + 8 * rg + 4 * hi);
+                    const float bias = sb[g * 128 + tok];
+                    f32x16 acc;
+#pragma unroll
+                    for (int r = 0; r < 16; ++r) acc[r] = 0.f;
+#pragma unroll
+                    for (int ks = 0; ks < 8; ++ks) {
+                        const bf16x8 af = *(const bf16x8*)(vT + (g2 * 64 + cblk * 32 + q32) * 136 + ks * 16 + hi * 8);
+                        const bf16x8 bf = *(const bf16x8*)(Ws + (g2 * 128 + tblk * 32 + q32) * 136 + ks * 16 + hi * 8);
+                        acc = __builtin_amdgcn_mfma_f32_32x32x16_bf16(af, bf, acc, 0, 0, 0);
+                    }
+#pragma unroll
+                    for (int rg = 0; rg < 4; ++rg) {
+                        const int c4 = g * 64 + cblk * 32 + 8 * rg + 4 * hi;
+                        const float u0 = gelu_t(bflo(ur[rg].x)), u1 = gelu_t(bfhi(ur[rg].x)), u2 = gelu_t(bflo(ur[rg].y)), u3 = gelu_t(bfhi(ur[rg].y));
+                        u32x2 w; w.x = cvtpk(u0 * (acc[4 * rg] + bias), u1 * (acc[4 * rg + 1] + bias)); w.y = cvtpk(u2 * (acc[4 * rg + 2] + bias), u3 * (acc[4 * rg + 3] + bias));
+                        *(u32x2*)(Bcat + (size_t)R * DM + 768 + c4) = w;
+                    }
+                }
+            } else if (it < nSGU + nPOOL) {
                 unsigned* xs = (unsigned*)lds;
-                for (int it = tid; it < 144 * 32; it += 512) { const int rr = it >> 5, c = it & 31; const int s = t0 - 8 + rr;
+#pragma unroll 3
+                for (int i2 = tid; i2 < 144 * 32; i2 += 512) { const int rr = i2 >> 5, c = i2 & 31; const int s = t0 - 8 + rr;
                     u32x4 v = (u32x4){0u, 0u, 0u, 0u};
                     if (s >= 0 && s < L) v = *(const u32x4*)(P + (size_t)(Rb + s) * NPC + 768 + c * 8);
                     *(u32x4*)(xs + rr * 128 + c * 4) = v; }
@@ -493,130 +568,159 @@
                     const float ic = 1.f / (float)(hi - lo); const unsigned xv = xs[(tt + 8) * 128 + cp];
                     *(unsigned*)(Bcat + (size_t)(R0 + tt) * DM + 2 * cp) = cvtpk(s0 * ic - bflo(xv), s1 * ic - bfhi(xv));
                 }
+            } else {
+                bf16_t* vs = (bf16_t*)lds;
+#pragma unroll 4
+                for (int i2 = tid; i2 < 128 * 16; i2 += 512) { const int tok = i2 >> 4, c = i2 & 15;
+                    *(u32x4*)(vs + tok * 136 + c * 8) = *(const u32x4*)(P + (size_t)(R0 + tok) * NPC + 640 + c * 8); }
                 __syncthreads();
-            }
-            {
-                bf16_t* vT = (bf16_t*)lds;
-                bf16_t* Ws = (bf16_t*)(lds + 69632);
-                const float* sn = a.in[I_SGUN] + l * 256;
-                for (int it = tid; it < 128 * 32; it += 512) { const int l32 = it & 31, tok = it >> 5;
-                    const u32x4 raw = *(const u32x4*)(P + (size_t)(R0 + tok) * NPC + 1280 + l32 * 8);
-                    float x[8] = {bflo(raw.x), bfhi(raw.x), bflo(raw.y), bfhi(raw.y), bflo(raw.z), bfhi(raw.z), bflo(raw.w), bfhi(raw.w)};
-                    float ss = 0.f;
-#pragma unroll
-                    for (int i = 0; i < 8; ++i) { x[i] = gelu_t(x[i]); ss += x[i] * x[i]; }
-                    ss += __shfl_xor(ss, 1); ss += __shfl_xor(ss, 2); ss += __shfl_xor(ss, 4); ss += __shfl_xor(ss, 8); ss += __shfl_xor(ss, 16);
-                    const float rinv = __builtin_amdgcn_rsqf(ss * (1.f / 256.f) + EPS);
-#pragma unroll
-                    for (int i = 0; i < 8; i += 2) { const unsigned pk = cvtpk(x[i] * rinv * sn[l32 * 8 + i], x[i + 1] * rinv * sn[l32 * 8 + i + 1]);
-                        vT[(l32 * 8 + i) * 136 + tok] = (bf16_t)(pk & 0xffffu); vT[(l32 * 8 + i + 1) * 136 + tok] = (bf16_t)(pk >> 16); }
-                }
-                const int q32 = lane & 31, hi = lane >> 5, cblk = wave & 1, tblk = wave >> 1;
-                const float* sb = a.in[I_SGUB] + (size_t)l * 4 * 128;
-                for (int g = 0; g < 4; ++g) {
-                    __syncthreads();
-                    const bf16_t* wsrc = (const bf16_t*)(ws + WS_SGUW) + g * 128 * 128;
-                    for (int it = tid; it < 128 * 16; it += 512) { const int r = it >> 4, c = it & 15; *(u32x4*)(Ws + r * 136 + c * 8) = *(const u32x4*)(wsrc + r * 128 + c * 8); }
-                    __syncthreads();
-                    f32x16 acc;
-#pragma unroll
-                    for (int r = 0; r < 16; ++r) acc[r] = 0.f;
-#pragma unroll
-                    for (int ks = 0; ks < 8; ++ks) {
-                        const bf16x8 af = *(const bf16x8*)(vT + (g * 64 + cblk * 32 + q32) * 136 + ks * 16 + hi * 8);
-                        const bf16x8 bf = *(const bf16x8*)(Ws + (tblk * 32 + q32) * 136 + ks * 16 + hi * 8);
-                        acc = __builtin_amdgcn_mfma_f32_32x32x16_bf16(af, bf, acc, 0, 0, 0);
-                    }
-                    const int tok = tblk * 32 + q32, R = R0 + tok; const float bias = sb[g * 128 + tok];
-#pragma unroll
-                    for (int rg = 0; rg < 4; ++rg) {
-                        const int c4 = g * 64 + cblk * 32 + 8 * rg + 4 * hi;
-                        const u32x2 ur = *(const u32x2*)(P + (size_t)R * NPC + 1024 + c4);
-                        const float u0 = gelu_t(bflo(ur.x)), u1 = gelu_t(bfhi(ur.x)), u2 = gelu_t(bflo(ur.y)), u3 = gelu_t(bfhi(ur.y));
-                        u32x2 w; w.x = cvtpk(u0 * (acc[4 * rg] + bias), u1 * (acc[4 * rg + 1] + bias)); w.y = cvtpk(u2 * (acc[4 * rg + 2] + bias), u3 * (acc[4 * rg + 3] + bias));
-                        *(u32x2*)(Bcat + (size_t)R * DM + 768 + c4) = w;
-                    }
-                }
-                __syncthreads();
+                const int posbase = lat ? t0 : SEQ + t0;
+                for (int i2 = tid; i2 < 128 * 16; i2 += 512) { const int vr = i2 & 127, pg = i2 >> 7;
+                    unsigned short e[8];
+#pragma unroll
+                    for (int i = 0; i < 8; ++i) { const int p = pg * 8 + i; const int kap = (p & ~12) | ((p & 4) << 1) | ((p & 8) >> 1); e[i] = vs[kap * 136 + vr]; }
+                    u32x4 w; w.x = e[0] | ((unsigned)e[1] << 16); w.y = e[2] | ((unsigned)e[3] << 16); w.z = e[4] | ((unsigned)e[5] << 16); w.w = e[6] | ((unsigned)e[7] << 16);
+                    *(u32x4*)(Vt + ((size_t)(b * 2 + (vr >> 6)) * 64 + (vr & 63)) * KVPOS + posbase + pg * 8) = w; }
+            }
+            __syncthreads();
+        } else {
+            const int R0 = (it - (nSGU + nPOOL + nV)) * 64; const bool lat = R0 < TL;
+            const bool full = lat || (l == 0);
+            const int nh = full ? 10 : 2, hbase = full ? 0 : 8;
+#pragma unroll 2
+            for (int i2 = tid; i2 < 64 * nh * 8; i2 += 512) {
+                const int l8 = i2 & 7, hr = i2 >> 3, tok = hr / nh, hh = hbase + (hr - tok * nh);
+                const int R = R0 + tok; const bool isq = hh < 8;
+                const bf16_t* src = P + (size_t)R * NPC + (isq ? hh * 64 : 512 + (hh - 8) * 64) + l8 * 8;
+                const u32x4 raw = *(const u32x4*)src;
+                float x[8] = {bflo(raw.x), bfhi(raw.x), bflo(raw.y), bfhi(raw.y), bflo(raw.z), bfhi(raw.z), bflo(raw.w), bfhi(raw.w)};
+                float ss = 0.f;
+#pragma unroll
+                for (int i = 0; i < 8; ++i) ss += x[i] * x[i];
+                ss += __shfl_xor(ss, 1); ss += __shfl_xor(ss, 2); ss += __shfl_xor(ss, 4);
+                const float rinv = __builtin_amdgcn_rsqf(ss * (1.f / 64.f) + EPS);
+                const float* gn = (isq ? qn : kn) + l8 * 8;
+                const f32x4 g0 = *(const f32x4*)gn, g1 = *(const f32x4*)(gn + 4);
+                float y[8], o[8];
+#pragma unroll
+                for (int i = 0; i < 4; ++i) { y[i] = x[i] * rinv * g0[i]; y[4 + i] = x[4 + i] * rinv * g1[i]; }
+                const int t = R & (SEQ - 1);
+                const int half = l8 >> 2, second = (l8 >> 1) & 1, fi0 = (l8 & 1) * 8;
+                const f32x4* rp = (const f32x4*)(rope + ((size_t)t * 32 + half * 16 + fi0) * 2);
+                f32x4 cs[4];
+                if (lat) {
+#pragma unroll
+                    for (int i = 0; i < 4; ++i) cs[i] = rp[i];
+                }
+#pragma unroll
+                for (int i = 0; i < 8; ++i) {
+                    const float partner = __shfl_xor(y[i], 2);
+                    if (lat) { const float cv = cs[i >> 1][(i & 1) * 2], sv = cs[i >> 1][(i & 1) * 2 + 1];
+                        o[i] = second ? (y[i] * cv + partner * sv) : (y[i] * cv - partner * sv); }
+                    else o[i] = y[i];
+                }
+                const float sc = isq ? QSCALE : 1.f;
+                u32x4 w; w.x = cvtpk(o[0] * sc, o[1] * sc); w.y = cvtpk(o[2] * sc, o[3] * sc); w.z = cvtpk(o[4] * sc, o[5] * sc); w.w = cvtpk(o[6] * sc, o[7] * sc);
+                bf16_t* dst = isq ? Bcat + (size_t)R * DM + 256 + hh * 64 + l8 * 8 : kbuf + (size_t)R * 128 + (hh - 8) * 64 + l8 * 8;
+                *(u32x4*)dst = w;
             }
         }
     }
 }
 
-__device__ __forceinline__ void attn_phase(const int tid, const Args& a, int l, unsigned char* lds) {
+__device__ __forceinline__ void attn_phase(const int tid, const Args& a, int l, unsigned char* lds, int dry) {
     const int lane = tid & 63, w = tid >> 6, q32 = lane & 31, hi = lane >> 5;
     bf16_t* Bcat = (bf16_t*)(a.ws + WS_AP); const bf16_t* kbuf = (const bf16_t*)(a.ws + WS_KB); const bf16_t* Vt = (const bf16_t*)(a.ws + WS_VT);
     const int G = gridDim.x, c = blockIdx.x;
-    const int per = (1024 + G - 1) / G;
-    const int nlat = (c * per >= 1024) ? 0 : ((c + 1) * per > 1024 ? 1024 - c * per : per);
-    const int nctx = (l == 0) ? ((128 - c + G - 1) / G > 0 && c < 128 ? (128 - c + G - 1) / G : 0) : 0;
+    const int per = (512 + G - 1) / G;
+    const int nlat = (c * per >= 512) ? 0 : ((c + 1) * per > 512 ? 512 - c * per : per);
+    const int nctx = (l == 0 && c < 64) ? (64 - c + G - 1) / G : 0;
     const int kr = tid >> 3, kc = tid & 7;
     for (int ui = 0; ui < nlat + nctx; ++ui) {
         int b, kvh, qrow0, jt0, NT;
-        if (ui < nlat) { const int u = c * per + ui; const int bk = u >> 5, qb = u & 31; b = bk >> 1; kvh = bk & 1; qrow0 = b * SEQ + qb * 64; jt0 = 0; NT = 36; }
-        else { const int u = c + (ui - nlat) * G; const int bk = u >> 2, qb = u & 3; b = bk >> 1; kvh = bk & 1; qrow0 = TL + b * CTXL + qb * 64; jt0 = 32; NT = 4; }
-        const int head = kvh * 4 + (w >> 1); const int myrow = qrow0 + 32 * (w & 1) + q32;
+        if (ui < nlat) { const int u = c * per + ui; const int bk = u >> 4, qb = u & 15; b = bk >> 1; kvh = bk & 1; qrow0 = b * SEQ + qb * 128; jt0 = 0; NT = 36; }
+        else { const int u = c + (ui - nlat) * G; const int bk = u >> 1, qb = u & 1; b = bk >> 1; kvh = bk & 1; qrow0 = TL + b * CTXL + qb * 128; jt0 = 32; NT = 4; }
+        const int head = kvh * 4 + (w >> 1); const int myrow = qrow0 + 64 * (w & 1) + q32;
         bf16_t* qp = Bcat + (size_t)myrow * DM + 256 + head * 64;
-        bf16x8 qf[4];
-#pragma unroll
-        for (int ds = 0; ds < 4; ++ds) qf[ds] = *(const bf16x8*)(qp + 16 * ds + hi * 8);
+        bf16x8 qf[2][4];
+#pragma unroll
+        for (int sb = 0; sb < 2; ++sb)
+#pragma unroll
+            for (int ds = 0; ds < 4; ++ds) qf[sb][ds] = *(const bf16x8*)(qp + (size_t)sb * 32 * DM + 16 * ds + hi * 8);
         const bf16_t* vsrc = Vt + ((size_t)(b * 2 + kvh) * 64 + kr) * KVPOS + kc * 8;
 #define KSRC(jt) (kbuf + (size_t)(((jt) < 32 ? b * SEQ + 64 * (jt) : TL + b * CTXL + 64 * ((jt) - 32)) + kr) * 128 + kvh * 64 + kc * 8)
         u32x4 kreg = *(const u32x4*)KSRC(jt0), vreg = *(const u32x4*)(vsrc + 64 * jt0);
         *(u32x4*)(lds + kr * 144 + kc * 16) = kreg; *(u32x4*)(lds + 18432 + kr * 144 + kc * 16) = vreg;
         __syncthreads();
-        f32x16 o0, o1;
-#pragma unroll
-        for (int r = 0; r < 16; ++r) { o0[r] = 0.f; o1[r] = 0.f; }
-        float mrun = -1e30f, lrun = 0.f;
+        f32x16 o0[2], o1[2];
+        float mrun[2], lrun[2];
+#pragma unroll
+        for (int sb = 0; sb < 2; ++sb) { mrun[sb] = -1e30f; lrun[sb] = 0.f;
+#pragma unroll
+            for (int r = 0; r < 16; ++r) { o0[sb][r] = 0.f; o1[sb][r] = 0.f; } }
         for (int j = 0; j < NT; ++j) {
             if (j + 1 < NT) { kreg = *(const u32x4*)KSRC(jt0 + j + 1); vreg = *(const u32x4*)(vsrc + 64 * (jt0 + j + 1)); }
             const unsigned char* Kb = lds + (j & 1) * 9216; const unsigned char* Vb = lds + 18432 + (j & 1) * 9216;
-            f32x16 p0, p1;
-#pragma unroll
-            for (int r = 0; r < 16; ++r) { p0[r] = 0.f; p1[r] = 0.f; }
+            f32x16 p0[2], p1[2];
+#pragma unroll
+            for (int sb = 0; sb < 2; ++sb)
+#pragma unroll
+                for (int r = 0; r < 16; ++r) { p0[sb][r] = 0.f; p1[sb][r] = 0.f; }
 #pragma unroll
             for (int ds = 0; ds < 4; ++ds) {
                 const bf16x8 k0 = *(const bf16x8*)(Kb + q32 * 144 + ds * 32 + hi * 16);
                 const bf16x8 k1 = *(const bf16x8*)(Kb + (32 + q32) * 144 + ds * 32 + hi * 16);
-                p0 = __builtin_amdgcn_mfma_f32_32x32x16_bf16(k0, qf[ds], p0, 0, 0, 0);
-                p1 = __builtin_amdgcn_mfma_f32_32x32x16_bf16(k1, qf[ds], p1, 0, 0, 0);
-            }
-            float mx = fmaxf(p0[0], p1[0]);
-#pragma unroll
-            for (int r = 1; r < 16; ++r) mx = fmaxf(mx, fmaxf(p0[r], p1[r]));
-            mx = fmaxf(mx, __shfl_xor(mx, 32));
-            const float mnew = fmaxf(mrun, mx); const float alpha = __builtin_amdgcn_exp2f(mrun - mnew); mrun = mnew;
-            float ls = 0.f;
-#pragma unroll
-            for (int r = 0; r < 16; ++r) { p0[r] = __builtin_amdgcn_exp2f(p0[r] - mnew); p1[r] = __builtin_amdgcn_exp2f(p1[r] - mnew); ls += p0[r] + p1[r]; }
-            lrun = lrun * alpha + ls;
-#pragma unroll
-            for (int r = 0; r < 16; ++r) { o0[r] *= alpha; o1[r] *= alpha; }
-            u32x4 pw[4];
-            pw[0] = (u32x4){cvtpk(p0[0], p0[1]), cvtpk(p0[2], p0[3]), cvtpk(p0[4], p0[5]), cvtpk(p0[6], p0[7])};
-            pw[1] = (u32x4){cvtpk(p0[8], p0[9]), cvtpk(p0[10], p0[11]), cvtpk(p0[12], p0[13]), cvtpk(p0[14], p0[15])};
-            pw[2] = (u32x4){cvtpk(p1[0], p1[1]), cvtpk(p1[2], p1[3]), cvtpk(p1[4], p1[5]), cvtpk(p1[6], p1[7])};
-            pw[3] = (u32x4){cvtpk(p1[8], p1[9]), cvtpk(p1[10], p1[11]), cvtpk(p1[12], p1[13]), cvtpk(p1[14], p1[15])};
+#pragma unroll
+                for (int sb = 0; sb < 2; ++sb) {
+                    p0[sb] = __builtin_amdgcn_mfma_f32_32x32x16_bf16(k0, qf[sb][ds], p0[sb], 0, 0, 0);
+                    p1[sb] = __builtin_amdgcn_mfma_f32_32x32x16_bf16(k1, qf[sb][ds], p1[sb], 0, 0, 0);
+                }
+            }
+            u32x4 pw[2][4];
+#pragma unroll
+            for (int sb = 0; sb < 2; ++sb) {
+                float mx = fmaxf(p0[sb][0], p1[sb][0]);
+#pragma unroll
+                for (int r = 1; r < 16; ++r) mx = fmaxf(mx, fmaxf(p0[sb][r], p1[sb][r]));
+                mx = fmaxf(mx, __shfl_xor(mx, 32));
+                const float mnew = fmaxf(mrun[sb], mx); const float alpha = __builtin_amdgcn_exp2f(mrun[sb] - mnew); mrun[sb] = mnew;
+                float ls = 0.f;
+#pragma unroll
+                for (int r = 0; r < 16; ++r) { p0[sb][r] = __builtin_amdgcn_exp2f(p0[sb][r] - mnew); p1[sb][r] = __builtin_amdgcn_exp2f(p1[sb][r] - mnew); ls += p0[sb][r] + p1[sb][r]; }
+                lrun[sb] = lrun[sb] * alpha + ls;
+#pragma unroll
+                for (int r = 0; r < 16; ++r) { o0[sb][r] *= alpha; o1[sb][r] *= alpha; }
+                pw[sb][0] = (u32x4){cvtpk(p0[sb][0], p0[sb][1]), cvtpk(p0[sb][2], p0[sb][3]), cvtpk(p0[sb][4], p0[sb][5]), cvtpk(p0[sb][6], p0[sb][7])};
+                pw[sb][1] = (u32x4){cvtpk(p0[sb][8], p0[sb][9]), cvtpk(p0[sb][10], p0[sb][11]), cvtpk(p0[sb][12], p0[sb][13]), cvtpk(p0[sb][14], p0[sb][15])};
+                pw[sb][2] = (u32x4){cvtpk(p1[sb][0], p1[sb][1]), cvtpk(p1[sb][2], p1[sb][3]), cvtpk(p1[sb][4], p1[sb][5]), cvtpk(p1[sb][6], p1[sb][7])};
+                pw[sb][3] = (u32x4){cvtpk(p1[sb][8], p1[sb][9]), cvtpk(p1[sb][10], p1[sb][11]), cvtpk(p1[sb][12], p1[sb][13]), cvtpk(p1[sb][14], p1[sb][15])};
+            }
 #pragma unroll
             for (int s = 0; s < 4; ++s) {
                 const bf16x8 v0 = *(const bf16x8*)(Vb + q32 * 144 + s * 32 + hi * 16);
                 const bf16x8 v1 = *(const bf16x8*)(Vb + (32 + q32) * 144 + s * 32 + hi * 16);
-                const bf16x8 pa = __builtin_bit_cast(bf16x8, pw[s]);
-                o0 = __builtin_amdgcn_mfma_f32_32x32x16_bf16(v0, pa, o0, 0, 0, 0);
-                o1 = __builtin_amdgcn_mfma_f32_32x32x16_bf16(v1, pa, o1, 0, 0, 0);
+#pragma unroll
+                for (int sb = 0; sb < 2; ++sb) {
+                    const bf16x8 pa = __builtin_bit_cast(bf16x8, pw[sb][s]);
+                    o0[sb] = __builtin_amdgcn_mfma_f32_32x32x16_bf16(v0, pa, o0[sb], 0, 0, 0);
+                    o1[sb] = __builtin_amdgcn_mfma_f32_32x32x16_bf16(v1, pa, o1[sb], 0, 0, 0);
+                }
             }
             if (j + 1 < NT) { unsigned char* Kn = lds + ((j + 1) & 1) * 9216; *(u32x4*)(Kn + kr * 144 + kc * 16) = kreg; *(u32x4*)(Kn + 18432 + kr * 144 + kc * 16) = vreg; }
             __syncthreads();
         }
 #undef KSRC
-        lrun += __shfl_xor(lrun, 32);
-        const float inv = 1.f / lrun;
-#pragma unroll
-        for (int rg = 0; rg < 4; ++rg) {
-            u32x2 w0; w0.x = cvtpk(o0[4 * rg] * inv, o0[4 * rg + 1] * inv); w0.y = cvtpk(o0[4 * rg + 2] * inv, o0[4 * rg + 3] * inv);
-            u32x2 w1; w1.x = cvtpk(o1[4 * rg] * inv, o1[4 * rg + 1] * inv); w1.y = cvtpk(o1[4 * rg + 2] * inv, o1[4 * rg + 3] * inv);
-            *(u32x2*)(qp + 8 * rg + 4 * hi) = w0; *(u32x2*)(qp + 32 + 8 * rg + 4 * hi) = w1;
+#pragma unroll
+        for (int sb = 0; sb < 2; ++sb) {
+            float lt = lrun[sb]; lt += __shfl_xor(lt, 32);
+            const float inv = 1.f / lt;
+            bf16_t* op = qp + (size_t)sb * 32 * DM;
+#pragma unroll
+            for (int rg = 0; rg < 4; ++rg) {
+                u32x2 w0; w0.x = cvtpk(o0[sb][4 * rg] * inv, o0[sb][4 * rg + 1] * inv); w0.y = cvtpk(o0[sb][4 * rg + 2] * inv, o0[sb][4 * rg + 3] * inv);
+                u32x2 w1; w1.x = cvtpk(o1[sb][4 * rg] * inv, o1[sb][4 * rg + 1] * inv); w1.y = cvtpk(o1[sb][4 * rg + 2] * inv, o1[sb][4 * rg + 3] * inv);
+                if (!dry) { *(u32x2*)(op + 8 * rg + 4 * hi) = w0; *(u32x2*)(op + 32 + 8 * rg + 4 * hi) = w1; }
+            }
         }
     }
 }
@@ -631,9 +735,14 @@
     float* hctx = (float*)(ws + WS_HCTX);
     LAS unsigned char* ldsl = (LAS unsigned char*)lds;
 
+    int second = 0; unsigned nbar = 0;
     for (int ph = a.ph_lo; ph < a.ph_hi; ++ph) {
         int tid = threadIdx.x; asm volatile("" : "+v"(tid));
         const int lane = tid & 63, wave = tid >> 6;
+        int kind;
+        { const int sp_ = ph < 11 ? ph - 2 : ph - 13;
+          kind = (ph == 0 || ph == 1 || ph == 11 || ph == 12) ? 0 : (ph == 22 ? 7 : ((sp_ == 0 || sp_ == 7) ? 1 : ((sp_ == 1 || sp_ == 6 || sp_ == 8) ? 2 : (sp_ == 2 ? 3 : (sp_ == 3 ? 4 : (sp_ == 4 ? 5 : 6)))))); }
+        const int dry = (REPEAT_MASK != 0) && ((REPEAT_MASK >> kind) & 1) && !second;
         if (ph == 0 || ph == 11) {
           if (ph == 0) {
             for (int i = blockIdx.x * 512 + tid; i < 6 * TT; i += gridDim.x * 512) ssq[TT + i] = 0.f;
@@ -657,7 +766,7 @@
                     float acc[17];
 #pragma unroll
                     for (int mb = 0; mb < 17; ++mb) acc[mb] = 0.f;
-#pragma unroll 4
+#pragma unroll 16
                     for (int k = 0; k < 128; ++k) { const float wv = wp[(size_t)k * NMOD];
 #pragma unroll
                         for (int mb = 0; mb < 17; ++mb) acc[mb] += sc[mb * DM + wave * 128 + k] * wv; }
@@ -718,9 +827,9 @@
                 const float* nrm = lastg ? nullptr : (jn == 0 ? a.in[I_NFFN1] : (jn == 1 ? a.in[I_NMIX] : a.in[I_NFFN2])) + (size_t)ln * DM;
                 const float* scl = lastg ? nullptr : modraw + (size_t)ln * 17 * NMOD + (3 * jn + 1) * DM;
                 float* ssqn = ssq + (size_t)(3 * l + j + 1) * TT;
-                pg8::EpiRes E{(uintptr_t)hin_l, (uintptr_t)hin_c - (uintptr_t)hin_l, (uintptr_t)a.out, (uintptr_t)hctx - (uintptr_t)a.out, modl + (3 * j + 2) * DM, sp == 6 ? 1.0f : 0.5f, nrm, scl, ssqn, lastg ? nullptr : Ap};
+                pg8::EpiRes E{(uintptr_t)hin_l, (uintptr_t)hin_c - (uintptr_t)hin_l, (uintptr_t)a.out, (uintptr_t)hctx - (uintptr_t)a.out, modl + (3 * j + 2) * DM, sp == 6 ? 1.0f : 0.5f, nrm, scl, ssqn, lastg ? nullptr : Ap, dry};
                 const bool wo = sp == 6; const int Kd = wo ? DM : DFF;
-                pg8::TileSched S = pg8::make_sched(nM, DM / 256, Kd);
+                pg8::TileSched S = wo ? pg8::make_sched(nM, DM / 256, Kd) : pg8::make_streamk(nM, DM / 256, Kd, (float*)(ws + WS_P), (unsigned*)(ws + WS_CTL) + 64, (unsigned)(ph + 1));
                 pg8::gemm_phase(tid, ldsl, (const bf16_t*)(ws + (wo ? WS_P : WS_G)), Kd, (const bf16_t*)(ws + (wo ? WS_WOUT : (sp == 1 ? WS_W2A : WS_W2B))), Kd, S, E);
             } else if (sp == 2) {
                 pg8::TileSched S = pg8::make_sched(l == 0 ? nMall : nMlat, NIN / 256, DM);
@@ -730,7 +839,7 @@
             } else if (sp == 3) {
                 post_phase(tid, a, l, lds);
             } else if (sp == 4) {
-                attn_phase(tid, a, l, lds);
+                attn_phase(tid, a, l, lds, dry);
             } else if (sp == 5) {
                 pg8::TileSched S = pg8::make_sched(l == 0 ? nMall : nMlat, DM / 256, DM);
                 S.nb = 3;
@@ -738,17 +847,24 @@
                 pg8::gemm_phase(tid, ldsl, Ap, DM, (const bf16_t*)(ws + WS_WCAT), DM, S, E);
             }
         }
+        if (REPEAT_MASK != 0) { if (dry) { second = 1; --ph; __syncthreads(); continue; } second = 0; }
         if (ph + 1 < a.ph_hi) {
             asm volatile("s_waitcnt vmcnt(0) lgkmcnt(0)" ::: "memory");
             __syncthreads();
             if (ph == a.ph_lo) { if (threadIdx.x == 0) __builtin_amdgcn_fence(__ATOMIC_RELEASE, "agent"); grid.sync(); if (threadIdx.x == 0) __builtin_amdgcn_fence(__ATOMIC_ACQUIRE, "agent"); }
-            else if (threadIdx.x == 0) {
-                unsigned* ctr = (unsigned*)(ws + WS_CTL);
-                __builtin_amdgcn_fence(__ATOMIC_RELEASE, "agent");
-                __hip_atomic_fetch_add(ctr, 1u, __ATOMIC_RELAXED, __HIP_MEMORY_SCOPE_AGENT);
-                const unsigned target = (unsigned)(ph - a.ph_lo) * gridDim.x;
-                while (__hip_atomic_load(ctr, __ATOMIC_RELAXED, __HIP_MEMORY_SCOPE_AGENT) < target) __builtin_amdgcn_s_sleep(2);
-                __builtin_amdgcn_fence(__ATOMIC_ACQUIRE, "agent");
+            else {
+              for (int bb = 0; bb <= EXTRA_BAR; ++bb) {
+                if (threadIdx.x == 0) {
+                    unsigned* ctr = (unsigned*)(ws + WS_CTL);
+                    __builtin_amdgcn_fence(__ATOMIC_RELEASE, "agent");
+                    __hip_atomic_fetch_add(ctr, 1u, __ATOMIC_RELAXED, __HIP_MEMORY_SCOPE_AGENT);
+                    ++nbar;
+                    const unsigned target = nbar * gridDim.x;
+                    while (__hip_atomic_load(ctr, __ATOMIC_RELAXED, __HIP_MEMORY_SCOPE_AGENT) < target) __builtin_amdgcn_s_sleep(2);
+                    __builtin_amdgcn_fence(__ATOMIC_ACQUIRE, "agent");
+                }
+                if (EXTRA_BAR) { asm volatile("s_waitcnt vmcnt(0)" ::: "memory"); __syncthreads(); }
+              }
             }
             asm volatile("s_waitcnt vmcnt(0)" ::: "memory");
             __syncthreads();
@@ -773,7 +889,7 @@
     a.out = (float*)d_out; a.ws = (unsigned char*)d_ws;
 #if MK_ONE_LAUNCH
     a.ph_lo = 0; a.ph_hi = NPHASES;
-    if (hipMemsetAsync((char*)d_ws + WS_CTL, 0, 4096, stream) != hipSuccess) { fprintf(stderr, "memset failed\n"); return; }
+    if (hipMemsetAsync((char*)d_ws + WS_CTL, 0, 16384, stream) != hipSuccess) { fprintf(stderr, "memset failed\n"); return; }
     void* args[] = {&a};
     hipError_t e = hipLaunchCooperativeKernel((const void*)fwd_megakernel, dim3(grid), dim3(512), args, LDS_BYTES, stream);
     if (e != hipSuccess) fprintf(stderr, "cooperative launch failed: %s (grid %d)\n", hipGetErrorString(e), grid);
```

Result: no change. 5.433 ms (-1.7%).
